# Kernel optimization log

Measured on AMD Instinct MI355X. Metric: run time of the kernel, lower is better.

Reference implementation:

```python
"""Hybrid YOCO-style decoder trunk (causal).

Layers 0..N_A-1 (self-decoder): RMSNorm -> native sparse attention (compressed-block, gathered
top-k selected-block and banded sliding-window branches, sigmoid-gated) -> residual; RMSNorm -> SwiGLU -> residual.
One shared K/V (per dilation group) is projected from RMSNorm of the stream after the last A layer.
Layers N_A..DEPTH-1 (cross-decoder): RMSNorm -> own queries, dilated sliding-window attention over the shared
K/V with three (window, dilation) head groups merged by softmax-denominator weights -> residual; SwiGLU -> residual.
A single T5 relative-position bias table (32 buckets x 16 heads) is added to every attention logit.
Input x: (BATCH, SEQ, D_MODEL) float32. Output: (BATCH, SEQ, D_MODEL).
"""
import math
import jax, jax.numpy as jnp
from jax import lax

D_MODEL = 1024
BATCH = 32
SEQ = 2048
DEPTH = 2

N_A_LAYERS = (DEPTH + 1) // 2
N_B_LAYERS = DEPTH - N_A_LAYERS
HEAD_DIM = 64
N_HEADS = D_MODEL // HEAD_DIM
N_KV = 4
GQA_R = N_HEADS // N_KV
KV_DIM = N_KV * HEAD_DIM
NUM_BUCKETS = 32
MAX_DISTANCE = 2048
CMP_BLOCK = 32
CMP_STRIDE = 16
CMP_HIDDEN = 256
SEL_BLOCK = 64
SEL_TOPN = 8
SEL_Q_CHUNK = 16
FORCE_BONUS = 100.0
WIN = 256
BAND_BLOCK = 128
DILATIONS = ((128, 1), (512, 4), (2048, 16))
N_DIL = len(DILATIONS)
FFN_HIDDEN = -(-8 * D_MODEL // (3 * 256)) * 256
RMS_EPS = 1e-6
NEG_INF = -1e30
A_IN_DIM = D_MODEL + 6 * KV_DIM + 3 * N_HEADS
B_Q_DIM = N_DIL * D_MODEL
SHARED_KV_DIM = N_DIL * 2 * KV_DIM


def rmsnorm(x, g):
    x32 = x.astype(jnp.float32)
    y = x32 * lax.rsqrt(jnp.mean(x32 * x32, axis=-1, keepdims=True) + RMS_EPS)
    return (y * g.astype(jnp.float32)).astype(x.dtype)


def t5_bucket(dist):
    """Causal T5 bucket of distance q_pos - k_pos (>= 0): 16 exact, 16 log-spaced up to MAX_DISTANCE."""
    max_exact = NUM_BUCKETS // 2
    d = jnp.maximum(dist, 0)
    log_ratio = jnp.log(jnp.maximum(d, max_exact).astype(jnp.float32) / max_exact) / math.log(MAX_DISTANCE / max_exact)
    large = max_exact + (log_ratio * (NUM_BUCKETS - max_exact)).astype(jnp.int32)
    return jnp.where(d < max_exact, d, jnp.minimum(large, NUM_BUCKETS - 1))


def masked_softmax(s, mask):
    """Unnormalised masked softmax in float32: returns (exp-weights, denominator, row max)."""
    s = jnp.where(mask, s.astype(jnp.float32), NEG_INF)
    m = jnp.max(s, axis=-1, keepdims=True)
    p = jnp.where(mask, jnp.exp(s - m), 0.0)
    return p, jnp.sum(p, axis=-1, keepdims=True), m


def banded_attention(q, k, v, max_dist, dist_scale, rel_bias):
    """Causal banded attention: query i sees keys j with 0 <= i - j <= max_dist.
    q: (N, L, G, R, dh); k, v: (N, L, G, dh); L multiple of BAND_BLOCK.
    dist_scale converts index distance to token distance for the position bias.
    Returns out (N, L, G, R, dh) float32 and log-sum-exp (N, L, G, R)."""
    n, L, G, R, dh = q.shape
    nb = L // BAND_BLOCK
    n_prev = -(-max_dist // BAND_BLOCK)
    pad = n_prev * BAND_BLOCK
    kw_len = (n_prev + 1) * BAND_BLOCK

    def windows(t):
        tp = jnp.pad(t, ((0, 0), (pad, 0), (0, 0), (0, 0))).reshape(n, nb + n_prev, BAND_BLOCK, G, dh)
        return jnp.concatenate([tp[:, j:j + nb] for j in range(n_prev + 1)], axis=2)

    kw, vw = windows(k), windows(v)
    qb = q.reshape(n, nb, BAND_BLOCK, G, R, dh)
    s = jnp.einsum('nbqgrd,nbkgd->nbgrqk', qb, kw).astype(jnp.float32) * dh ** -0.5
    qi = jnp.arange(BAND_BLOCK)[:, None]
    ki = jnp.arange(kw_len)[None, :]
    dist = pad + qi - ki
    key_pos = jnp.arange(nb)[:, None, None] * BAND_BLOCK - pad + ki[None]
    mask = (dist >= 0) & (dist <= max_dist) & (key_pos >= 0)
    bias = rel_bias[t5_bucket(dist * dist_scale)].reshape(BAND_BLOCK, kw_len, G, R).transpose(2, 3, 0, 1)
    p, denom, m = masked_softmax(s + bias, mask[None, :, None, None])
    o = jnp.einsum('nbgrqk,nbkgd->nbqgrd', p, vw.astype(jnp.float32))
    o = o / denom[..., 0].transpose(0, 1, 4, 2, 3)[..., None]
    lse = (jnp.log(denom) + m)[..., 0].transpose(0, 1, 4, 2, 3).reshape(n, L, G, R)
    return o.reshape(n, L, G, R, dh), lse


def dilated_group_attention(q, k, v, dilation, window, rel_bias):
    """Query t attends t, t-d, t-2d, ..., t-window (keys gathered by stride d).
    q: (B, S, G, R, dh); k, v: (B, S, G, dh). Returns out (B,S,G,R,dh), lse (B,S,G,R)."""
    B, S = q.shape[:2]
    L = S // dilation
    Lp = -(-L // BAND_BLOCK) * BAND_BLOCK

    def to_sub(t):
        rest = t.shape[2:]
        t = t.reshape((B, L, dilation) + rest)
        t = jnp.moveaxis(t, 2, 1).reshape((B * dilation, L) + rest)
        return jnp.pad(t, ((0, 0), (0, Lp - L)) + ((0, 0),) * len(rest))

    def from_sub(t):
        rest = t.shape[2:]
        t = t[:, :L].reshape((B, dilation, L) + rest)
        return jnp.moveaxis(t, 1, 2).reshape((B, S) + rest)

    o, lse = banded_attention(to_sub(q), to_sub(k), to_sub(v), window // dilation, dilation, rel_bias)
    return from_sub(o), from_sub(lse)


def nsa_attention(h, w_in, b_gate, pe_k, w1_k, w2_k, pe_v, w1_v, w2_v, w_out, rel_bias):
    B, S, _ = h.shape
    proj = h @ w_in
    splits = [D_MODEL + i * KV_DIM for i in range(7)]
    q, kc, vc, ks, vs, kwn, vwn, gl = jnp.split(proj, splits, axis=-1)
    q = q.reshape(B, S, N_KV, GQA_R, HEAD_DIM)
    kvh = lambda t: t.reshape(B, S, N_KV, HEAD_DIM)
    scale = HEAD_DIM ** -0.5
    t_pos = jnp.arange(S)

    n_c = (S - CMP_BLOCK) // CMP_STRIDE + 1
    starts = jnp.arange(n_c) * CMP_STRIDE
    tok_idx = starts[:, None] + jnp.arange(CMP_BLOCK)[None, :]

    def compress(t, pe, w1, w2):
        blk = t[:, tok_idx] + pe[:, None, :]
        blk = jnp.moveaxis(blk, 3, 2).reshape(B, n_c, N_KV, CMP_BLOCK * HEAD_DIM)
        return jax.nn.gelu(blk @ w1) @ w2

    k_cmp = compress(kvh(kc), pe_k, w1_k, w2_k)
    v_cmp = compress(kvh(vc), pe_v, w1_v, w2_v)
    dist_c = t_pos[:, None] - (starts + CMP_BLOCK - 1)[None, :]
    bias_c = rel_bias[t5_bucket(dist_c)].reshape(S, n_c, N_KV, GQA_R).transpose(2, 3, 0, 1)
    s = jnp.einsum('bsgrd,bngd->bgrsn', q, k_cmp).astype(jnp.float32) * scale
    p, denom, _ = masked_softmax(s + bias_c, dist_c >= 0)
    p_cmp = p / jnp.maximum(denom, 1e-30)
    o_cmp = jnp.einsum('bgrsn,bngd->bsgrd', p_cmp, v_cmp.astype(jnp.float32))

    n_sel = S // SEL_BLOCK
    top_n = min(SEL_TOPN, n_sel)
    ci = jnp.arange(n_c)[:, None] * CMP_STRIDE
    sj = jnp.arange(n_sel)[None, :] * SEL_BLOCK
    overlap = ((ci < sj + SEL_BLOCK) & (ci + CMP_BLOCK > sj)).astype(jnp.float32)
    imp = jnp.einsum('bgrsn,nj->bgsj', p_cmp, overlap)
    blk_j = jnp.arange(n_sel)[None, :]
    cur = (t_pos // SEL_BLOCK)[:, None]
    forced = (blk_j == 0) | (blk_j == cur) | (blk_j == cur - 1)
    score = jnp.where(forced, imp + FORCE_BONUS, jnp.where(blk_j <= cur, imp, -1.0))
    _, sel_idx = lax.top_k(score, top_n)

    k_blocks = kvh(ks).reshape(B, n_sel, SEL_BLOCK, N_KV, HEAD_DIM).transpose(0, 3, 1, 2, 4)
    v_blocks = kvh(vs).reshape(B, n_sel, SEL_BLOCK, N_KV, HEAD_DIM).transpose(0, 3, 1, 2, 4)
    n_chunk = S // SEL_Q_CHUNK
    q_ch = jnp.moveaxis(q.reshape(B, n_chunk, SEL_Q_CHUNK, N_KV, GQA_R, HEAD_DIM), 1, 0)
    idx_ch = jnp.moveaxis(sel_idx.reshape(B, N_KV, n_chunk, SEL_Q_CHUNK, top_n), 2, 0)
    c0 = jnp.arange(n_chunk) * SEL_Q_CHUNK
    b_ix = jnp.arange(B)[:, None, None, None]
    g_ix = jnp.arange(N_KV)[None, :, None, None]
    rb_g = rel_bias.reshape(NUM_BUCKETS, N_KV, GQA_R).transpose(1, 0, 2)
    n_keys = top_n * SEL_BLOCK

    def sel_chunk(args):
        qc, ic, start = args
        kg = k_blocks[b_ix, g_ix, ic].reshape(B, N_KV, SEL_Q_CHUNK, n_keys, HEAD_DIM)
        vg = v_blocks[b_ix, g_ix, ic].reshape(B, N_KV, SEL_Q_CHUNK, n_keys, HEAD_DIM)
        kpos = (ic[..., None] * SEL_BLOCK + jnp.arange(SEL_BLOCK)).reshape(B, N_KV, SEL_Q_CHUNK, n_keys)
        dist = (start + jnp.arange(SEL_Q_CHUNK))[:, None] - kpos
        bias = jnp.moveaxis(rb_g[g_ix, t5_bucket(dist)], -1, 3)
        s_sel = jnp.einsum('bcgrd,bgckd->bgcrk', qc, kg).astype(jnp.float32) * scale + bias
        p_sel, den, _ = masked_softmax(s_sel, (dist >= 0)[:, :, :, None, :])
        return jnp.einsum('bgcrk,bgckd->bcgrd', p_sel / jnp.maximum(den, 1e-30), vg.astype(jnp.float32))

    o_sel = jnp.moveaxis(lax.map(sel_chunk, (q_ch, idx_ch, c0)), 0, 1).reshape(B, S, N_KV, GQA_R, HEAD_DIM)

    o_win, _ = banded_attention(q, kvh(kwn), kvh(vwn), WIN - 1, 1, rel_bias)

    g = jax.nn.sigmoid((gl + b_gate).astype(jnp.float32)).reshape(B, S, N_KV, GQA_R, 3)
    o = g[..., 0:1] * o_cmp + g[..., 1:2] * o_sel + g[..., 2:3] * o_win
    return o.reshape(B, S, D_MODEL).astype(h.dtype) @ w_out


def dilated_attention(h, w_q, k_shared, v_shared, w_out, rel_bias):
    B, S, _ = h.shape
    q = (h @ w_q).reshape(B, S, N_DIL, N_KV, GQA_R, HEAD_DIM)
    outs, lses = [], []
    for gi, (window, dilation) in enumerate(DILATIONS):
        o, lse = dilated_group_attention(q[:, :, gi], k_shared[:, :, gi], v_shared[:, :, gi], dilation, window, rel_bias)
        outs.append(o)
        lses.append(lse)
    alpha = jax.nn.softmax(jnp.stack(lses, axis=-1), axis=-1)
    o = jnp.einsum('bsgrdi,bsgri->bsgrd', jnp.stack(outs, axis=-1), alpha)
    return o.reshape(B, S, D_MODEL).astype(h.dtype) @ w_out


def swiglu(h, w_up, w_down):
    a, b = jnp.split(h @ w_up, 2, axis=-1)
    return (jax.nn.silu(a) * b) @ w_down


def setup_inputs(seed: int = 0) -> dict:
    key = jax.random.key(seed)
    ks = jax.random.split(key, 20)
    f32 = jnp.float32
    nrm = lambda k, shape, s: s * jax.random.normal(k, shape, f32)
    w = lambda k, shape, fan_in: jax.random.normal(k, shape, f32) * fan_in ** -0.5
    gain = lambda k, shape: 1.0 + 0.05 * jax.random.normal(k, shape, f32)
    cmp_in = CMP_BLOCK * HEAD_DIM
    return {
        "x": jax.random.normal(ks[0], (BATCH, SEQ, D_MODEL), f32),
        "rel_bias": nrm(ks[1], (NUM_BUCKETS, N_HEADS), 0.5),
        "norm_mix": gain(ks[2], (DEPTH, D_MODEL)),
        "norm_ffn": gain(ks[3], (DEPTH, D_MODEL)),
        "a_w_in": w(ks[4], (N_A_LAYERS, D_MODEL, A_IN_DIM), D_MODEL),
        "a_b_gate": nrm(ks[5], (N_A_LAYERS, 3 * N_HEADS), 0.1),
        "a_pe_k": nrm(ks[6], (N_A_LAYERS, CMP_BLOCK, HEAD_DIM), 0.1),
        "a_w1_k": w(ks[7], (N_A_LAYERS, cmp_in, CMP_HIDDEN), cmp_in),
        "a_w2_k": w(ks[8], (N_A_LAYERS, CMP_HIDDEN, HEAD_DIM), CMP_HIDDEN),
        "a_pe_v": nrm(ks[9], (N_A_LAYERS, CMP_BLOCK, HEAD_DIM), 0.1),
        "a_w1_v": w(ks[10], (N_A_LAYERS, cmp_in, CMP_HIDDEN), cmp_in),
        "a_w2_v": w(ks[11], (N_A_LAYERS, CMP_HIDDEN, HEAD_DIM), CMP_HIDDEN),
        "a_w_out": w(ks[12], (N_A_LAYERS, D_MODEL, D_MODEL), D_MODEL),
        "kv_norm": gain(ks[13], (D_MODEL,)),
        "kv_w": w(ks[14], (D_MODEL, SHARED_KV_DIM), D_MODEL),
        "b_w_q": w(ks[15], (N_B_LAYERS, D_MODEL, B_Q_DIM), D_MODEL),
        "b_w_out": w(ks[16], (N_B_LAYERS, D_MODEL, D_MODEL), D_MODEL),
        "ffn_w_up": w(ks[17], (DEPTH, D_MODEL, 2 * FFN_HIDDEN), D_MODEL),
        "ffn_w_down": w(ks[18], (DEPTH, FFN_HIDDEN, D_MODEL), FFN_HIDDEN),
        "final_norm": gain(ks[19], (D_MODEL,)),
    }


def reference(x, rel_bias, norm_mix, norm_ffn, a_w_in, a_b_gate, a_pe_k, a_w1_k, a_w2_k, a_pe_v, a_w1_v, a_w2_v,
              a_w_out, kv_norm, kv_w, b_w_q, b_w_out, ffn_w_up, ffn_w_down, final_norm):
    B, S, _ = x.shape
    k_shared = v_shared = None
    for layer in range(DEPTH):
        h = rmsnorm(x, norm_mix[layer])
        if layer < N_A_LAYERS:
            i = layer
            mix = nsa_attention(h, a_w_in[i], a_b_gate[i], a_pe_k[i], a_w1_k[i], a_w2_k[i],
                                a_pe_v[i], a_w1_v[i], a_w2_v[i], a_w_out[i], rel_bias)
        else:
            if layer == N_A_LAYERS:
                kv = (rmsnorm(x, kv_norm) @ kv_w).reshape(B, S, N_DIL, 2, N_KV, HEAD_DIM)
                k_shared, v_shared = kv[:, :, :, 0], kv[:, :, :, 1]
            j = layer - N_A_LAYERS
            mix = dilated_attention(h, b_w_q[j], k_shared, v_shared, b_w_out[j], rel_bias)
        x = x + mix.astype(x.dtype)
        x = x + swiglu(rmsnorm(x, norm_ffn[layer]), ffn_w_up[layer], ffn_w_down[layer]).astype(x.dtype)
    return rmsnorm(x, final_norm)
```

## Files before the change

### kernel.hip

```cpp
#include <hip/hip_runtime.h>
#include <hip/hip_cooperative_groups.h>
#include <cstdio>
namespace cg = cooperative_groups;

#define LAS __attribute__((address_space(3)))
typedef unsigned short bf16_t;
typedef short bf16x8 __attribute__((ext_vector_type(8)));
typedef float f32x4 __attribute__((ext_vector_type(4)));
typedef float f32x16 __attribute__((ext_vector_type(16)));
typedef unsigned u32x4 __attribute__((ext_vector_type(4)));
typedef unsigned u32x2 __attribute__((ext_vector_type(2)));
typedef unsigned long long u64;

constexpr int T_TOK = 65536, DM = 1024, SEQ = 2048, FFH = 2816;
constexpr size_t MiB = 1ull << 20;
constexpr size_t OFF_WIN = 0, OFF_WOUTA = 6 * MiB, OFF_WUP0 = 8 * MiB, OFF_WUP1 = 19 * MiB, OFF_WDN0 = 30 * MiB, OFF_WDN1 = 36 * MiB,
                 OFF_WQKVB = 42 * MiB, OFF_WOUTB = 51 * MiB, OFF_W1 = 53 * MiB  , OFF_W2 = 55 * MiB  ,
                 OFF_BIASP = 55 * MiB + 128 * 1024, OFF_KCMP = 56 * MiB, OFF_VCMPT = 58 * MiB, OFF_GATE = 60 * MiB, OFF_H = 72 * MiB,
                 OFF_O = 200 * MiB, OFF_BIG = 328 * MiB, WS_NEED = 1024 * MiB;
constexpr size_t OFF_QA = OFF_BIG, OFF_BRA = OFF_BIG + 128 * MiB  , OFF_ACT = OFF_BIG,
                 OFF_QB = OFF_BIG, OFF_KVB = OFF_BIG + 384 * MiB  , OFF_G1 = OFF_O;
constexpr int LDS_STAGE = 131072, LDS_NEG = 132608  , LDS_LUT = 133120, LDS_BIAS = LDS_LUT + 2048, LDS_TOTAL = LDS_BIAS + 2048;
constexpr float LOG2E = 1.4426950408889634f;
constexpr float SC2 = 0.125f * LOG2E;

struct Params { const float* in[20]; float* out; unsigned char* ws; };

__device__ __forceinline__ unsigned cvt_pk_bf16(float lo, float hi) { unsigned r; asm volatile("v_cvt_pk_bf16_f32 %0, %1, %2" : "=v"(r) : "v"(lo), "v"(hi)); return r; }
__device__ __forceinline__ bf16_t f2bf(float f) { return (bf16_t)(cvt_pk_bf16(f, 0.f) & 0xffffu); }
__device__ __forceinline__ u32x4 pack8(f32x4 a, f32x4 b) { u32x4 o; o.x = cvt_pk_bf16(a[0], a[1]); o.y = cvt_pk_bf16(a[2], a[3]); o.z = cvt_pk_bf16(b[0], b[1]); o.w = cvt_pk_bf16(b[2], b[3]); return o; }
__device__ __forceinline__ float fexp2(float x) { return __builtin_amdgcn_exp2f(x); }
__device__ __forceinline__ float frcp(float x) { return __builtin_amdgcn_rcpf(x); }
__device__ __forceinline__ float sigmoidf_(float x) { return frcp(1.f + fexp2(-x * LOG2E)); }
__device__ __forceinline__ float wave_sum(float v) {
#pragma unroll
    for (int o = 1; o < 64; o <<= 1) v += __shfl_xor(v, o);
    return v;
}
__device__ __forceinline__ f32x16 mfma32(bf16x8 a, bf16x8 b, f32x16 c) { return __builtin_amdgcn_mfma_f32_32x32x16_bf16(a, b, c, 0, 0, 0); }
#define LDS_WAIT() asm volatile("s_waitcnt lgkmcnt(0)" ::: "memory")

namespace pg8 {
constexpr int BM = 256, BK = 64, HALF = 128, HTB = HALF * BK * 2, NXCD = 8, WGM = 8;
__device__ __forceinline__ int lds_byte(int r, int c) { const int st = (r >> 4) * 2 + (c >> 5), rr = r & 15, cc = c & 31, ob = rr * 64 + cc * 2; return st * 1024 + (ob ^ (((ob >> 9) & 1) << 5)); }
__device__ __forceinline__ void stage_rc(int b, int& R, int& C) { const int st = b / 1024, sb = b % 1024, swz = sb ^ (((sb >> 9) & 1) << 5); R = (st >> 1) * 16 + swz / 64; C = (st & 1) * 32 + (swz % 64) / 2; }
__device__ __forceinline__ int perm32(int rho) { const int n = rho >> 4, i = rho & 15; return 8 * (i >> 2) + 4 * n + (i & 3); }
struct Unit { int pm, pn; };
struct Gemm { const char* A; const char* Bt; int K; int lda; int amode; size_t a_pn_step; };
struct StaticOrder {
    int nM, nN, nwg, G, c;
    __device__ void init(int nM_, int nN_, int G_, int c_) { nM = nM_; nN = nN_; nwg = nM * nN; G = G_; c = c_; }
    __device__ bool next(int i, Unit& u) const {
        const long L = (long)i * G + c; if (L >= nwg) return false;
        int wgid = (int)L; { const int q = nwg / NXCD, r = nwg % NXCD, xcd = wgid % NXCD, off = wgid / NXCD; wgid = (xcd < r ? xcd * (q + 1) : r * (q + 1) + (xcd - r) * q) + off; }
        const int nig = WGM * nN, gid = wgid / nig, fm = gid * WGM, gsz = (nM - fm) < WGM ? (nM - fm) : WGM;
        u.pm = fm + ((wgid % nig) % gsz); u.pn = (wgid % nig) / gsz; return true;
    }
};

template <class Epi>
__device__ __forceinline__ void gemm_phase(LAS unsigned char* lds, const Gemm g, const StaticOrder& S, const Epi& E) {
    const int tid = threadIdx.x, wid = __builtin_amdgcn_readfirstlane(tid >> 6), lane = tid & 63, wr = wid >> 2, wc = wid & 3, fr = lane & 15, fq = lane >> 4;
    const int K = g.K, nt = K / BK;
    unsigned voffA[2], voffB[2];
#pragma unroll
    for (int i = 0; i < 2; ++i) { int R, C; stage_rc(tid * 16 + i * 8192, R, C); const int Rb = (R & ~31) + perm32(R & 31);
        voffA[i] = g.amode ? (unsigned)((R >> 2) * 8192 + (R & 3) * 128 + C * 2) : (unsigned)(R * g.lda + C) * 2u;
        voffB[i] = (unsigned)(Rb * K + C) * 2u; }
    const size_t kstepA = g.amode ? 512 : (size_t)(BK * 2), kstepB = (size_t)(BK * 2);
    const size_t hstepA = g.amode ? (size_t)262144 : (size_t)HALF * g.lda * 2, hstepB = (size_t)HALF * K * 2;
    const size_t tstepA = 2 * hstepA, tstepB = 2 * hstepB;
    const unsigned ldsw = (unsigned)wid * 1024u;
    const int aoff = lds_byte(wr * 64 + fr, fq * 8), boff = lds_byte(wc * 32 + fr, fq * 8);
#define PG8_SA(b, h) (((b) * 2 + (h)) * HTB)
#define PG8_SB(b, h) ((4 + (b) * 2 + (h)) * HTB)
#define PG8_STAGE(bufoff, gbase, voff) do { _Pragma("unroll") for (int _i = 0; _i < 2; ++_i) \
        __builtin_amdgcn_global_load_lds((const unsigned*)((const char*)(gbase) + (voff)[_i]), (LAS unsigned*)(lds + (bufoff) + ldsw + _i * 8192), 16, 0, 0); } while (0)
#define PG8_LDA(dst, b, h) do { _Pragma("unroll") for (int m = 0; m < 4; ++m) _Pragma("unroll") for (int k = 0; k < 2; ++k) dst[m][k] = *(const LAS bf16x8*)(lds + PG8_SA(b, h) + aoff + m * 2048 + k * 1024); } while (0)
#define PG8_LDB(dst, b, h) do { _Pragma("unroll") for (int n = 0; n < 2; ++n) _Pragma("unroll") for (int k = 0; k < 2; ++k) dst[n][k] = *(const LAS bf16x8*)(lds + PG8_SB(b, h) + boff + n * 2048 + k * 1024); } while (0)
#define PG8_MMA(ai, bj, At, Bt) do { __builtin_amdgcn_s_setprio(1); _Pragma("unroll") for (int m = 0; m < 4; ++m) _Pragma("unroll") for (int n = 0; n < 2; ++n) _Pragma("unroll") for (int k = 0; k < 2; ++k) \
        acc[ai][bj][m][n] = __builtin_amdgcn_mfma_f32_16x16x32_bf16(Bt[n][k], At[m][k], acc[ai][bj][m][n], 0, 0, 0); __builtin_amdgcn_s_setprio(0); } while (0)
#define PG8_WAIT_V(n) asm volatile("s_waitcnt vmcnt(" #n ")" ::: "memory")
#define PG8_WAIT_L(n) asm volatile("s_waitcnt lgkmcnt(" #n ")" ::: "memory")
#define PG8_BAR __builtin_amdgcn_s_barrier()
#define PG8_SCHED __builtin_amdgcn_sched_barrier(0)
    Unit cur, nxt; int ui = 0;
    if (!S.next(0, cur)) return;
    f32x4 acc[2][2][4][2];
#pragma unroll
    for (int a = 0; a < 2; ++a)
#pragma unroll
        for (int b = 0; b < 2; ++b)
#pragma unroll
            for (int m = 0; m < 4; ++m)
#pragma unroll
                for (int n = 0; n < 2; ++n) acc[a][b][m][n] = (f32x4){0.f, 0.f, 0.f, 0.f};
    bf16x8 At[4][2], B0[2][2], B1[2][2];
    const char* cA = g.A + (size_t)cur.pm * tstepA + (size_t)cur.pn * g.a_pn_step; const char* cB = g.Bt + (size_t)cur.pn * tstepB;
    PG8_STAGE(PG8_SB(0, 0), cB, voffB); PG8_STAGE(PG8_SA(0, 0), cA, voffA); PG8_STAGE(PG8_SB(0, 1), cB + hstepB, voffB); PG8_STAGE(PG8_SA(0, 1), cA + hstepA, voffA);
    if (wr == 1) PG8_BAR;
    PG8_WAIT_V(4); PG8_BAR;
    PG8_STAGE(PG8_SB(1, 0), cB + kstepB, voffB); PG8_STAGE(PG8_SA(1, 0), cA + kstepA, voffA); PG8_STAGE(PG8_SB(1, 1), cB + hstepB + kstepB, voffB);
    PG8_WAIT_V(6); PG8_BAR;
    for (;;) {
        const bool has_next = S.next(ui + 1, nxt);
        const char* nA = has_next ? g.A + (size_t)nxt.pm * tstepA + (size_t)nxt.pn * g.a_pn_step : cA; const char* nB = has_next ? g.Bt + (size_t)nxt.pn * tstepB : cB;
        for (int t = 0; t < nt; t += 2) {
            const bool last = (t == nt - 2);
            const char* a1 = cA + (size_t)(t + 1) * kstepA;
            const char* a2 = last ? nA : cA + (size_t)(t + 2) * kstepA; const char* b2 = last ? nB : cB + (size_t)(t + 2) * kstepB;
            const char* a3 = a2 + kstepA; const char* b3 = b2 + kstepB;
            PG8_LDB(B0, 0, 0); PG8_SCHED; PG8_LDA(At, 0, 0); PG8_STAGE(PG8_SA(1, 1), a1 + hstepA, voffA);
            PG8_WAIT_L(8); PG8_BAR; PG8_WAIT_L(0); PG8_MMA(0, 0, At, B0); PG8_BAR; PG8_SCHED;
            PG8_LDB(B1, 0, 1); PG8_STAGE(PG8_SB(0, 0), b2, voffB);
            PG8_BAR; PG8_WAIT_L(0); PG8_MMA(0, 1, At, B1); PG8_BAR;
            PG8_LDA(At, 0, 1); PG8_STAGE(PG8_SA(0, 0), a2, voffA);
            PG8_BAR; PG8_WAIT_L(0); PG8_MMA(1, 0, At, B0); PG8_BAR; PG8_SCHED;
            PG8_STAGE(PG8_SB(0, 1), b2 + hstepB, voffB);
            PG8_WAIT_V(6); PG8_BAR; PG8_MMA(1, 1, At, B1); PG8_BAR;
            PG8_LDB(B0, 1, 0); PG8_SCHED; PG8_LDA(At, 1, 0); PG8_STAGE(PG8_SA(0, 1), a2 + hstepA, voffA);
            PG8_WAIT_L(8); PG8_BAR; PG8_WAIT_L(0); PG8_MMA(0, 0, At, B0); PG8_BAR; PG8_SCHED;
            PG8_LDB(B1, 1, 1); PG8_STAGE(PG8_SB(1, 0), b3, voffB);
            PG8_BAR; PG8_WAIT_L(0); PG8_MMA(0, 1, At, B1); PG8_BAR;
            PG8_LDA(At, 1, 1); PG8_STAGE(PG8_SA(1, 0), a3, voffA);
            PG8_BAR; PG8_WAIT_L(0); PG8_MMA(1, 0, At, B0); PG8_BAR; PG8_SCHED;
            PG8_STAGE(PG8_SB(1, 1), b3 + hstepB, voffB);
            PG8_WAIT_V(6); PG8_BAR; PG8_MMA(1, 1, At, B1); PG8_BAR;
        }
        E(acc, cur, wr, wc, fr, fq);
        if (!has_next) break;
#pragma unroll
        for (int a = 0; a < 2; ++a)
#pragma unroll
            for (int b = 0; b < 2; ++b)
#pragma unroll
                for (int m = 0; m < 4; ++m)
#pragma unroll
                    for (int n = 0; n < 2; ++n) acc[a][b][m][n] = (f32x4){0.f, 0.f, 0.f, 0.f};
        cur = nxt; cA = nA; cB = nB; ++ui;
    }
    PG8_WAIT_V(0);
    if (wr == 0) PG8_BAR;
    PG8_BAR;
#undef PG8_SA
#undef PG8_SB
#undef PG8_STAGE
#undef PG8_LDA
#undef PG8_LDB
#undef PG8_MMA
#undef PG8_WAIT_V
#undef PG8_WAIT_L
#undef PG8_BAR
#undef PG8_SCHED
}
}
using pg8::Unit;
typedef f32x4 Acc[2][2][4][2];

#define OPAQUE(v) asm volatile("" : "+v"(v))
struct EpiWin {
    unsigned char* ws; const float* b_gate;
    __device__ __forceinline__ void operator()(const Acc& acc, const Unit& u, int wr, int wc, int fr, int fq) const {
        const int pn = u.pn; const unsigned rl = wr * 64 + fr, cw = wc * 32 + 8 * fq; const size_t rowt = (size_t)u.pm * 256;
        if (pn < 4) {
            unsigned char* base = ws + OFF_QA + (rowt * 1024 + pn * 256) * 2; unsigned lo = (rl * 1024 + cw) * 2; OPAQUE(lo);
#pragma unroll
            for (int ai = 0; ai < 2; ++ai)
#pragma unroll
                for (int m = 0; m < 4; ++m)
#pragma unroll
                    for (int bj = 0; bj < 2; ++bj) *(u32x4*)(base + (lo + (unsigned)(((ai * 128 + m * 16) * 1024 + bj * 128) * 2))) = pack8(acc[ai][bj][m][0], acc[ai][bj][m][1]);
        } else if (pn < 10) {
            const int br = pn - 4;
            const int b = u.pm >> 3, tb = (u.pm & 7) * 8;
            if (br == 3 || br == 5) {
                unsigned char* base = ws + OFF_BRA + (size_t)br * 32 * MiB + ((size_t)b * 4 * 2048 * 64 + (size_t)tb * 2048) * 2;
                unsigned lo = ((cw >> 6) * 2048 * 64 + ((wr * 4 + ((cw & 63) >> 5)) * 128 + ((fr >> 2) & 1) * 32 + (cw & 31)) * 8 + ((fr >> 3) << 2) + (fr & 3)) * 2; OPAQUE(lo);
#pragma unroll
                for (int ai = 0; ai < 2; ++ai)
#pragma unroll
                    for (int m = 0; m < 4; ++m)
#pragma unroll
                        for (int bj = 0; bj < 2; ++bj) { const f32x4 v0 = acc[ai][bj][m][0], v1 = acc[ai][bj][m][1];
                            const unsigned co = (unsigned)((bj * 2 * 2048 * 64 + (((ai * 4 + (m >> 1)) * 4 + (m & 1)) * 64) * 8) * 2);
#pragma unroll
                            for (int e = 0; e < 4; ++e) { *(bf16_t*)(base + (lo + co + (unsigned)(e * 16))) = f2bf(v0[e]); *(bf16_t*)(base + (lo + co + (unsigned)((e + 4) * 16))) = f2bf(v1[e]); } }
            } else if (br == 2 || br == 4) {
                unsigned char* base = ws + OFF_BRA + (size_t)br * 32 * MiB + ((size_t)b * 4 * 2048 * 64 + (size_t)tb * 2048) * 2;
                unsigned lo = ((cw >> 6) * 2048 * 64 + ((wr * 8 + ((cw & 63) >> 4)) * 64 + ((cw >> 3) & 1) * 32 + fr) * 8) * 2; OPAQUE(lo);
#pragma unroll
                for (int ai = 0; ai < 2; ++ai)
#pragma unroll
                    for (int m = 0; m < 4; ++m)
#pragma unroll
                        for (int bj = 0; bj < 2; ++bj) *(u32x4*)(base + (lo + (unsigned)((bj * 2 * 2048 * 64 + ((ai * 4 + (m >> 1)) * 4 * 64 + (m & 1) * 16) * 8) * 2))) = pack8(acc[ai][bj][m][0], acc[ai][bj][m][1]);
            } else {
                unsigned char* base = ws + OFF_BRA + (size_t)br * 32 * MiB + rowt * 256 * 2; unsigned lo = (rl * 256 + cw) * 2; OPAQUE(lo);
#pragma unroll
                for (int ai = 0; ai < 2; ++ai)
#pragma unroll
                    for (int m = 0; m < 4; ++m)
#pragma unroll
                        for (int bj = 0; bj < 2; ++bj) *(u32x4*)(base + (lo + (unsigned)(((ai * 128 + m * 16) * 256 + bj * 128) * 2))) = pack8(acc[ai][bj][m][0], acc[ai][bj][m][1]);
            }
        } else {
            if (cw < 48) {
                unsigned char* base = ws + OFF_GATE + rowt * 48 * 4; unsigned lo = (rl * 48 + cw) * 4; OPAQUE(lo);
                float bg[8];
#pragma unroll
                for (int e = 0; e < 8; ++e) bg[e] = (cw + e < 48) ? b_gate[cw + e] : 0.f;
#pragma unroll
                for (int ai = 0; ai < 2; ++ai)
#pragma unroll
                    for (int m = 0; m < 4; ++m) { const f32x4 v0 = acc[ai][0][m][0], v1 = acc[ai][0][m][1];
#pragma unroll
                        for (int e = 0; e < 4; ++e) { if (cw + e < 48) *(float*)(base + (lo + (unsigned)(((ai * 128 + m * 16) * 48 + e) * 4))) = sigmoidf_(v0[e] + bg[e]);
                            if (cw + 4 + e < 48) *(float*)(base + (lo + (unsigned)(((ai * 128 + m * 16) * 48 + e + 4) * 4))) = sigmoidf_(v1[e] + bg[4 + e]); } }
            }
        }
    }
};
struct EpiQKVB {
    unsigned char* ws;
    __device__ __forceinline__ void operator()(const Acc& acc, const Unit& u, int wr, int wc, int fr, int fq) const {
        const int pn = u.pn; const unsigned rl = wr * 64 + fr, cw = wc * 32 + 8 * fq; const size_t rowt = (size_t)u.pm * 256;
        if (pn < 12) {
            unsigned char* base = ws + OFF_QB + (rowt * 3072 + pn * 256) * 2; unsigned lo = (rl * 3072 + cw) * 2; OPAQUE(lo);
#pragma unroll
            for (int ai = 0; ai < 2; ++ai)
#pragma unroll
                for (int m = 0; m < 4; ++m)
#pragma unroll
                    for (int bj = 0; bj < 2; ++bj) *(u32x4*)(base + (lo + (unsigned)(((ai * 128 + m * 16) * 3072 + bj * 128) * 2))) = pack8(acc[ai][bj][m][0], acc[ai][bj][m][1]);
        } else {
            const int idx = pn - 12, gi = idx >> 1, isV = idx & 1, dsh = 2 * gi, lsh = 11 - dsh, b = u.pm >> 3, sb = ((u.pm & 7) * 256) >> dsh;
            unsigned posl = ((rl & ((1u << dsh) - 1u)) << lsh) + (rl >> dsh) + sb; OPAQUE(posl);
            unsigned char* base = ws + OFF_KVB + (size_t)idx * 32 * MiB + ((size_t)b * 4 * 2048 * 64) * 2;
            if (isV) {
                unsigned lo = ((cw >> 6) * 2048 * 64 + (((cw & 63) >> 5) * 128 + (cw & 31)) * 8) * 2; OPAQUE(lo);
#pragma unroll
                for (int ai = 0; ai < 2; ++ai)
#pragma unroll
                    for (int m = 0; m < 4; ++m) { const unsigned p = posl + (unsigned)((ai * 128 + m * 16) >> dsh), kk = p & 31u, k16 = kk & 15u;
                        const unsigned po = (((p >> 5) * 4 + (kk >> 4)) * 64 + ((k16 >> 2) & 1u) * 32) * 16 + (((k16 >> 3) << 2) + (k16 & 3u)) * 2;
#pragma unroll
                        for (int bj = 0; bj < 2; ++bj) { const f32x4 v0 = acc[ai][bj][m][0], v1 = acc[ai][bj][m][1];
#pragma unroll
                            for (int e = 0; e < 4; ++e) { *(bf16_t*)(base + (lo + po + (unsigned)(bj * 2 * 2048 * 64 * 2 + e * 16))) = f2bf(v0[e]);
                                *(bf16_t*)(base + (lo + po + (unsigned)(bj * 2 * 2048 * 64 * 2 + (e + 4) * 16))) = f2bf(v1[e]); } } }
            } else {
                unsigned lo = ((cw >> 6) * 2048 * 64 + (((cw & 63) >> 4) * 64 + ((cw >> 3) & 1) * 32) * 8) * 2; OPAQUE(lo);
#pragma unroll
                for (int ai = 0; ai < 2; ++ai)
#pragma unroll
                    for (int m = 0; m < 4; ++m) { const unsigned p = posl + (unsigned)((ai * 128 + m * 16) >> dsh), po = ((p >> 5) * 256 + (p & 31u)) * 16;
#pragma unroll
                        for (int bj = 0; bj < 2; ++bj) *(u32x4*)(base + (lo + po + (unsigned)(bj * 2 * 2048 * 64 * 2))) = pack8(acc[ai][bj][m][0], acc[ai][bj][m][1]); }
            }
        }
    }
};
struct EpiResid {
    const float* xin; float* xout;
    __device__ __forceinline__ void operator()(const Acc& acc, const Unit& u, int wr, int wc, int fr, int fq) const {
        const unsigned rl = wr * 64 + fr, cw = wc * 32 + 8 * fq; const size_t t0 = ((size_t)u.pm * 256 * 1024 + u.pn * 256) * 4;
        const unsigned char* bi = (const unsigned char*)xin + t0; unsigned char* bo = (unsigned char*)xout + t0; unsigned lo = (rl * 1024 + cw) * 4; OPAQUE(lo);
#pragma unroll
        for (int ai = 0; ai < 2; ++ai)
#pragma unroll
            for (int m = 0; m < 4; ++m)
#pragma unroll
                for (int bj = 0; bj < 2; ++bj) { const unsigned o = lo + (unsigned)(((ai * 128 + m * 16) * 1024 + bj * 128) * 4);
                    const f32x4 a = *(const f32x4*)(bi + o), c = *(const f32x4*)(bi + o + 16);
                    *(f32x4*)(bo + o) = a + acc[ai][bj][m][0]; *(f32x4*)(bo + o + 16) = c + acc[ai][bj][m][1]; }
    }
};
struct EpiSwiglu {
    unsigned char* act;
    __device__ __forceinline__ void operator()(const Acc& acc, const Unit& u, int wr, int wc, int fr, int fq) const {
        const unsigned rl = wr * 64 + fr, cw = wc * 32 + 8 * fq; unsigned char* base = act + ((size_t)u.pm * 256 * FFH + u.pn * 128) * 2; unsigned lo = (rl * FFH + cw) * 2; OPAQUE(lo);
#pragma unroll
        for (int ai = 0; ai < 2; ++ai)
#pragma unroll
            for (int m = 0; m < 4; ++m) { f32x4 h0, h1;
#pragma unroll
                for (int e = 0; e < 4; ++e) { const float a0 = acc[ai][0][m][0][e], a1 = acc[ai][0][m][1][e];
                    h0[e] = a0 * sigmoidf_(a0) * acc[ai][1][m][0][e]; h1[e] = a1 * sigmoidf_(a1) * acc[ai][1][m][1][e]; }
                *(u32x4*)(base + (lo + (unsigned)((ai * 128 + m * 16) * FFH * 2))) = pack8(h0, h1); }
    }
};
struct EpiCmp1 {
    unsigned char* ws;
    __device__ __forceinline__ void operator()(const Acc& acc, const Unit& u, int wr, int wc, int fr, int fq) const {
        const int kv = u.pn; const unsigned rl = wr * 64 + fr, cw = wc * 32 + 8 * fq;
        unsigned char* base = ws + OFF_G1 + (((size_t)kv * 16384 + (size_t)u.pm * 256) * 256) * 2; unsigned lo = (rl * 256 + cw) * 2; OPAQUE(lo);
        const unsigned char* bp = ws + OFF_BIASP + (size_t)kv * 8 * 256 * 4; unsigned blo = cw * 4; OPAQUE(blo);
#pragma unroll
        for (int bj = 0; bj < 2; ++bj) {
            float bias[8];
#pragma unroll
            for (int e = 0; e < 8; ++e) { float sb = 0.f;
#pragma unroll
                for (int q = 0; q < 8; ++q) sb += *(const float*)(bp + (blo + (unsigned)((q * 256 + bj * 128 + e) * 4))); bias[e] = sb; }
#pragma unroll
            for (int ai = 0; ai < 2; ++ai)
#pragma unroll
                for (int m = 0; m < 4; ++m) { f32x4 h0, h1;
#pragma unroll
                    for (int e = 0; e < 4; ++e) {
                        const float x0 = acc[ai][bj][m][0][e] + bias[e], x1 = acc[ai][bj][m][1][e] + bias[4 + e];
                        const float u0 = 0.7978845608028654f * (x0 + 0.044715f * x0 * x0 * x0), u1 = 0.7978845608028654f * (x1 + 0.044715f * x1 * x1 * x1);
                        h0[e] = x0 * sigmoidf_(2.f * u0); h1[e] = x1 * sigmoidf_(2.f * u1); }
                    *(u32x4*)(base + (lo + (unsigned)(((ai * 128 + m * 16) * 256 + bj * 128) * 2))) = pack8(h0, h1); }
        }
    }
};

__device__ __forceinline__ void conv_weight(const float* W, int K, int N, const float* gain, bf16_t* WT, int row_off, int mode, LAS float* scr, int gw, int NGW, int lane) {
    const int nnb = (N + 31) / 32, nitems = (K / 64) * nnb;
    for (int item = gw; item < nitems; item += NGW) {
        const int kb = item / nnb, nb = item % nnb, k0 = 64 * kb, n0 = 32 * nb;
#pragma unroll 8
        for (int i = 0; i < 32; ++i) { const int kk = 2 * i + (lane >> 5), n = n0 + (lane & 31);
            float v = (n < N) ? W[(size_t)(k0 + kk) * N + n] : 0.f; if (gain) v *= gain[k0 + kk]; scr[kk * 33 + (lane & 31)] = v; }
        LDS_WAIT();
        int dr0 = row_off + n0;
        if (mode == 1) dr0 = (n0 < FFH) ? ((n0 >> 7) * 256 + (n0 & 127)) : ((((n0 - FFH) >> 7) * 256) + 128 + ((n0 - FFH) & 127));
        const int c = lane & 7;
#pragma unroll
        for (int j = 0; j < 4; ++j) { const int nn = (lane >> 3) + 8 * j; const LAS float* s = scr + (8 * c) * 33 + nn;
            u32x4 o; o.x = cvt_pk_bf16(s[0 * 33], s[1 * 33]); o.y = cvt_pk_bf16(s[2 * 33], s[3 * 33]); o.z = cvt_pk_bf16(s[4 * 33], s[5 * 33]); o.w = cvt_pk_bf16(s[6 * 33], s[7 * 33]);
            if (n0 + nn < N) *(u32x4*)(WT + (size_t)(dr0 + nn) * K + k0 + 8 * c) = o; }
        LDS_WAIT();
    }
}
__device__ __forceinline__ void norm_rows(const float* x, bf16_t* h, int gw, int NGW, int lane) {
    for (int row = gw; row < T_TOK; row += NGW) {
        const f32x4* xr = (const f32x4*)(x + (size_t)row * DM) + lane; f32x4 v[4]; float s = 0.f;
#pragma unroll
        for (int j = 0; j < 4; ++j) { v[j] = xr[64 * j]; s += (v[j][0] * v[j][0] + v[j][1] * v[j][1]) + (v[j][2] * v[j][2] + v[j][3] * v[j][3]); }
        const float r = 1.f / sqrtf(wave_sum(s) * (1.f / DM) + 1e-6f);
        u32x2* o = (u32x2*)(h + (size_t)row * DM) + lane;
#pragma unroll
        for (int j = 0; j < 4; ++j) { u32x2 w; w.x = cvt_pk_bf16(v[j][0] * r, v[j][1] * r); w.y = cvt_pk_bf16(v[j][2] * r, v[j][3] * r); o[64 * j] = w; }
    }
}
__device__ __forceinline__ void final_norm_rows(float* x, const float* gain, int gw, int NGW, int lane) {
    f32x4 gv[4];
#pragma unroll
    for (int j = 0; j < 4; ++j) gv[j] = ((const f32x4*)gain)[lane + 64 * j];
    for (int row = gw; row < T_TOK; row += NGW) {
        f32x4* xr = (f32x4*)(x + (size_t)row * DM) + lane; f32x4 v[4]; float s = 0.f;
#pragma unroll
        for (int j = 0; j < 4; ++j) { v[j] = xr[64 * j]; s += (v[j][0] * v[j][0] + v[j][1] * v[j][1]) + (v[j][2] * v[j][2] + v[j][3] * v[j][3]); }
        const float r = 1.f / sqrtf(wave_sum(s) * (1.f / DM) + 1e-6f);
#pragma unroll
        for (int j = 0; j < 4; ++j) xr[64 * j] = v[j] * r * gv[j];
    }
}

struct SoftState { float m, l; f32x16 o0, o1; };
struct KFrag { bf16x8 k0, k1, k2, k3; };
__device__ __forceinline__ bf16x8 ld_v8(const char* p) { const u64 lo = *(const u64*)p, hi = *(const u64*)(p + 16); u32x4 t; t.x = (unsigned)lo; t.y = (unsigned)(lo >> 32); t.z = (unsigned)hi; t.w = (unsigned)(hi >> 32); return __builtin_bit_cast(bf16x8, t); }
__device__ __forceinline__ bf16x8 pk_lo(const f32x16& p) { u32x4 t; t.x = cvt_pk_bf16(p[0], p[1]); t.y = cvt_pk_bf16(p[2], p[3]); t.z = cvt_pk_bf16(p[4], p[5]); t.w = cvt_pk_bf16(p[6], p[7]); return __builtin_bit_cast(bf16x8, t); }
__device__ __forceinline__ bf16x8 pk_hi(const f32x16& p) { u32x4 t; t.x = cvt_pk_bf16(p[8], p[9]); t.y = cvt_pk_bf16(p[10], p[11]); t.z = cvt_pk_bf16(p[12], p[13]); t.w = cvt_pk_bf16(p[14], p[15]); return __builtin_bit_cast(bf16x8, t); }
__device__ __forceinline__ void load_k(KFrag& f, const char* kp) { f.k0 = *(const bf16x8*)kp; f.k1 = *(const bf16x8*)(kp + 1024); f.k2 = *(const bf16x8*)(kp + 2048); f.k3 = *(const bf16x8*)(kp + 3072); }
__device__ __forceinline__ void tile_compute(SoftState& st, const bf16x8 (&qf)[4], const KFrag& f, const char* vp, const LAS unsigned char* lds, unsigned vb, int dist0, int max_dist, bool masked) {
    const bf16x8 v00 = *(const bf16x8*)vp, v01 = *(const bf16x8*)(vp + 1024), v10 = *(const bf16x8*)(vp + 2048), v11 = *(const bf16x8*)(vp + 3072);
    f32x16 s = {0.f, 0.f, 0.f, 0.f, 0.f, 0.f, 0.f, 0.f, 0.f, 0.f, 0.f, 0.f, 0.f, 0.f, 0.f, 0.f};
    s = mfma32(f.k0, qf[0], s); s = mfma32(f.k1, qf[1], s); s = mfma32(f.k2, qf[2], s); s = mfma32(f.k3, qf[3], s);
    f32x16 t;
#pragma unroll
    for (int i = 0; i < 16; ++i) t[i] = s[i] * SC2 + *(const LAS float*)(lds + vb + 4 * (27 - ((i & 3) + 8 * (i >> 2))));
    if (masked) {
#pragma unroll
        for (int i = 0; i < 16; ++i) t[i] = ((unsigned)(dist0 - ((i & 3) + 8 * (i >> 2))) <= (unsigned)max_dist) ? t[i] : -__builtin_inff();
    }
    float mx = fmaxf(fmaxf(fmaxf(t[0], t[1]), fmaxf(t[2], t[3])), fmaxf(fmaxf(t[4], t[5]), fmaxf(t[6], t[7])));
    mx = fmaxf(mx, fmaxf(fmaxf(fmaxf(t[8], t[9]), fmaxf(t[10], t[11])), fmaxf(fmaxf(t[12], t[13]), fmaxf(t[14], t[15]))));
    mx = fmaxf(mx, __shfl_xor(mx, 32));
    if (__builtin_amdgcn_ballot_w64(mx > st.m) != 0ull) { const float mnew = fmaxf(mx, st.m), alpha = fexp2(st.m - mnew); st.l *= alpha; st.o0 *= alpha; st.o1 *= alpha; st.m = mnew; }
    float ls = 0.f;
#pragma unroll
    for (int i = 0; i < 16; ++i) { t[i] = fexp2(t[i] - st.m); ls += t[i]; }
    st.l += ls;
    const bf16x8 pb0 = pk_lo(t), pb1 = pk_hi(t);
    st.o0 = mfma32(v00, pb0, st.o0); st.o0 = mfma32(v01, pb1, st.o0); st.o1 = mfma32(v10, pb0, st.o1); st.o1 = mfma32(v11, pb1, st.o1);
}
__device__ __forceinline__ void soft_init(SoftState& st) { st.m = -1e30f; st.l = 0.f;
#pragma unroll
    for (int i = 0; i < 16; ++i) { st.o0[i] = 0.f; st.o1[i] = 0.f; } }

__device__ __forceinline__ void run_range(SoftState& st, const bf16x8 (&qf)[4], const char* Kl, const char* Vl, int kt_lo, int kt_hi,
                                          int qpos, int qmin, int qmax, int max_dist, unsigned tb_head, const LAS unsigned char* lds, int h) {
    KFrag A, B;
    load_k(A, Kl + (size_t)kt_lo * 4096);
#pragma unroll 1
    for (int kt = kt_lo; kt <= kt_hi; ++kt) {
        if (kt + 1 <= kt_hi) load_k(B, Kl + (size_t)(kt + 1) * 4096);
        const int kbase = 32 * kt, dist0 = qpos - kbase - 4 * h; const unsigned vb = tb_head + (unsigned)(4 * (dist0 - 27));
        const bool masked = !(qmin - kbase - 31 >= 0 && qmax - kbase <= max_dist);
        tile_compute(st, qf, A, Vl + (size_t)kt * 4096, lds, vb, dist0, max_dist, masked);
        A = B;
    }
}

constexpr int ATT_TAB = 1024  , ATT_HS_A = 2056  , ATT_HS_B = 136  , ATT_NEG = LDS_NEG;

__device__ __forceinline__ void phaseA_attn(unsigned char* ws, LAS unsigned char* lds, int gw, int NGW, int lane) {
    const int r = lane & 31, h = lane >> 5, tk = r >> 2, rr = r & 3;
    const LAS unsigned char* lut = lds + LDS_LUT; const LAS float* bias2 = (const LAS float*)(lds + LDS_BIAS);
    { LAS float* tab = (LAS float*)(lds + ATT_TAB);
      for (int i = threadIdx.x; i < 16 * ATT_HS_A; i += 512) { const int hd = i / ATT_HS_A, d = i - hd * ATT_HS_A; tab[i] = d < 2048 ? bias2[(int)lut[d] * 16 + hd] : 0.f; }
      if (threadIdx.x < 256) ((LAS float*)lds)[threadIdx.x] = 0.f;
      if (threadIdx.x < 64) ((LAS float*)(lds + ATT_NEG))[threadIdx.x] = -__builtin_inff();
      __syncthreads(); }
    for (int item = gw; item < 32768; item += NGW) {
        const int bg = item >> 8, ti = ((item & 255) + 16 * (item >> 11)) & 255, b = bg >> 2, g = bg & 3, s0 = ti * 8, s = s0 + tk, head = g * 4 + rr, cur = s0 >> 6;
        const size_t tok = (size_t)b * 2048 + s;
        const LAS float* bias2h = bias2 + head;
        const unsigned tb_head = (unsigned)(ATT_TAB + head * ATT_HS_A * 4);
        bf16x8 qf[4];
        { const char* qp = (const char*)ws + OFF_QA + (tok * 1024 + head * 64 + 8 * h) * 2;
#pragma unroll
          for (int ks = 0; ks < 4; ++ks) qf[ks] = *(const bf16x8*)(qp + 32 * ks); }
        const float* gp = (const float*)(ws + OFF_GATE) + tok * 48 + head * 3; const float g_cmp = gp[0], g_sel = gp[1], g_win = gp[2];
        unsigned tp[16]; unsigned sel;
        {
            const char* Kc = (const char*)ws + OFF_KCMP + (size_t)bg * 128 * 128; const char* Vc = (const char*)ws + OFF_VCMPT + (size_t)bg * 64 * 256;
            f32x16 sc[4];
#pragma unroll
            for (int c = 0; c < 4; ++c) { const char* kp = Kc + (32 * c + r) * 128 + 16 * h; f32x16 a = {0.f, 0.f, 0.f, 0.f, 0.f, 0.f, 0.f, 0.f, 0.f, 0.f, 0.f, 0.f, 0.f, 0.f, 0.f, 0.f};
#pragma unroll
                for (int ks = 0; ks < 4; ++ks) a = mfma32(*(const bf16x8*)(kp + 32 * ks), qf[ks], a); sc[c] = a; }
            __builtin_amdgcn_sched_barrier(0);
            float mx = -1e30f;
#pragma unroll
            for (int c = 0; c < 4; ++c)
#pragma unroll
                for (int i = 0; i < 16; ++i) { const int n = 32 * c + (i & 3) + 8 * (i >> 2) + 4 * h, dist = s - 16 * n - 31; const bool valid = dist >= 0; const int idx = dist < 0 ? 0 : dist;
                    const float t = valid ? sc[c][i] * SC2 + bias2h[(int)lut[idx] * 16] : -1e30f; sc[c][i] = t; mx = fmaxf(mx, t); }
            mx = fmaxf(mx, __shfl_xor(mx, 32)); float l = 0.f;
#pragma unroll
            for (int c = 0; c < 4; ++c)
#pragma unroll
                for (int i = 0; i < 16; ++i) { const float pv = sc[c][i] > -1e29f ? fexp2(sc[c][i] - mx) : 0.f; sc[c][i] = pv; l += pv; }
            l += __shfl_xor(l, 32); const float inv = 1.f / fmaxf(l, 1e-30f);
#pragma unroll
            for (int c = 0; c < 4; ++c) sc[c] *= inv;
            __builtin_amdgcn_sched_barrier(0);
            f32x16 oc0 = {0.f, 0.f, 0.f, 0.f, 0.f, 0.f, 0.f, 0.f, 0.f, 0.f, 0.f, 0.f, 0.f, 0.f, 0.f, 0.f}, oc1 = oc0;
#pragma unroll
            for (int c = 0; c < 4; ++c) { const bf16x8 pb0 = pk_lo(sc[c]), pb1 = pk_hi(sc[c]); const char* vp0 = Vc + r * 256 + (32 * c + 4 * h) * 2; const char* vp1 = vp0 + 32 * 256;
                oc0 = mfma32(ld_v8(vp0), pb0, oc0); oc0 = mfma32(ld_v8(vp0 + 32), pb1, oc0); oc1 = mfma32(ld_v8(vp1), pb0, oc1); oc1 = mfma32(ld_v8(vp1 + 32), pb1, oc1); }
            oc0 *= g_cmp; oc1 *= g_cmp;
#pragma unroll
            for (int q = 0; q < 8; ++q) { tp[q] = cvt_pk_bf16(oc0[2 * q], oc0[2 * q + 1]); tp[8 + q] = cvt_pk_bf16(oc1[2 * q], oc1[2 * q + 1]); }
            __builtin_amdgcn_sched_barrier(0);
            float own[16], oth[16], pl[16];
#pragma unroll
            for (int cgi = 0; cgi < 16; ++cgi) pl[cgi] = __shfl_xor(sc[cgi >> 2][4 * (cgi & 3) + 3], 32);
#pragma unroll
            for (int cgi = 0; cgi < 16; ++cgi) { const int c = cgi >> 2, q4 = 4 * (cgi & 3); float v = (sc[c][q4] + sc[c][q4 + 1]) + (sc[c][q4 + 2] + sc[c][q4 + 3]);
                const float prevh0 = cgi > 0 ? pl[cgi > 0 ? cgi - 1 : 0] : 0.f; v += h ? pl[cgi] : prevh0;
                v += __shfl_xor(v, 1); v += __shfl_xor(v, 2); own[cgi] = v; }
#pragma unroll
            for (int cgi = 0; cgi < 16; ++cgi) oth[cgi] = __shfl_xor(own[cgi], 32);
            __builtin_amdgcn_sched_barrier(0);
            float cand[32];
#pragma unroll
            for (int cgi = 0; cgi < 16; ++cgi) { const float ve = h ? oth[cgi] : own[cgi], vo = h ? own[cgi] : oth[cgi];
                cand[2 * cgi] = (2 * cgi >= 1 && 2 * cgi <= cur - 2) ? ve : -2.f; cand[2 * cgi + 1] = (2 * cgi + 1 <= cur - 2) ? vo : -2.f; }
            float prev = 3.0e38f;
#pragma unroll 1
            for (int round = 0; round < 5; ++round) { float best = -1.f;
#pragma unroll
                for (int j = 0; j < 32; ++j) { const float v = cand[j] < prev ? cand[j] : -2.f; best = fmaxf(best, v); }
                prev = best; }
            const float thr = fmaxf(prev, 0.f);
            sel = 1u | (1u << cur) | (cur > 0 ? (1u << (cur - 1)) : 0u);
#pragma unroll
            for (int j = 1; j < 32; ++j) sel |= (cand[j] >= thr) ? (1u << j) : 0u;
        }
        {
            unsigned um = sel; um |= __shfl_xor(um, 4); um |= __shfl_xor(um, 8); um |= __shfl_xor(um, 16); um = __builtin_amdgcn_readfirstlane(um);
            const char* Kl = (const char*)ws + OFF_BRA + 2 * 32 * MiB + (size_t)bg * 2048 * 128 + lane * 16;
            const char* Vl = (const char*)ws + OFF_BRA + 3 * 32 * MiB + (size_t)bg * 2048 * 128 + lane * 16;
            SoftState st; soft_init(st);
            KFrag A, B; int half = 0, kb = 64 * __builtin_ctz(um), kbn = 0; bool has;
            load_k(A, Kl + (size_t)kb * 128);
#pragma unroll 1
            for (;;) {
                if (half) um &= um - 1; half ^= 1; has = um != 0u; if (has) { kbn = 64 * __builtin_ctz(um) + 32 * half; load_k(B, Kl + (size_t)kbn * 128); }
                { const int jb = kb >> 6, dist0 = s - kb - 4 * h; const unsigned vb = ((sel >> jb) & 1u) ? tb_head + (unsigned)(4 * (dist0 - 27)) : (unsigned)ATT_NEG;
                  tile_compute(st, qf, A, Vl + (size_t)kb * 128, lds, vb, dist0, 1 << 20, jb >= cur); }
                if (!has) break; kb = kbn; A = B;
            }
            const float lt = st.l + __shfl_xor(st.l, 32), sc = g_sel / fmaxf(lt, 1e-30f);
#pragma unroll
            for (int q = 0; q < 8; ++q) { tp[q] = cvt_pk_bf16(__uint_as_float(tp[q] << 16) + st.o0[2 * q] * sc, __uint_as_float(tp[q] & 0xffff0000u) + st.o0[2 * q + 1] * sc);
                tp[8 + q] = cvt_pk_bf16(__uint_as_float(tp[8 + q] << 16) + st.o1[2 * q] * sc, __uint_as_float(tp[8 + q] & 0xffff0000u) + st.o1[2 * q + 1] * sc); }
        }
        {
            const char* Kl = (const char*)ws + OFF_BRA + 4 * 32 * MiB + (size_t)bg * 2048 * 128 + lane * 16;
            const char* Vl = (const char*)ws + OFF_BRA + 5 * 32 * MiB + (size_t)bg * 2048 * 128 + lane * 16;
            SoftState st; soft_init(st);
            const int lo = s0 - 255, kt_lo = lo < 0 ? 0 : (lo >> 5), kt_hi = (s0 + 7) >> 5;
            run_range(st, qf, Kl, Vl, kt_lo, kt_hi, s, s0, s0 + 7, 255, tb_head, lds, h);
            const float lt = st.l + __shfl_xor(st.l, 32), sc = g_win / fmaxf(lt, 1e-30f);
#pragma unroll
            for (int q = 0; q < 8; ++q) { tp[q] = cvt_pk_bf16(__uint_as_float(tp[q] << 16) + st.o0[2 * q] * sc, __uint_as_float(tp[q] & 0xffff0000u) + st.o0[2 * q + 1] * sc);
                tp[8 + q] = cvt_pk_bf16(__uint_as_float(tp[8 + q] << 16) + st.o1[2 * q] * sc, __uint_as_float(tp[8 + q] & 0xffff0000u) + st.o1[2 * q + 1] * sc); }
        }
        { unsigned char* op = ws + OFF_O + (tok * 1024 + head * 64 + 4 * h) * 2;
#pragma unroll
          for (int q = 0; q < 4; ++q) { u32x2 w; w.x = tp[2 * q]; w.y = tp[2 * q + 1]; *(u32x2*)(op + 16 * q) = w; u32x2 w2; w2.x = tp[8 + 2 * q]; w2.y = tp[8 + 2 * q + 1]; *(u32x2*)(op + 64 + 16 * q) = w2; } }
    }
}

__device__ __forceinline__ void phaseB_attn(unsigned char* ws, LAS unsigned char* lds, int gw, int NGW, int lane) {
    const int r = lane & 31, h = lane >> 5, tk = r >> 2, rr = r & 3;
    const LAS unsigned char* lut = lds + LDS_LUT; const LAS float* bias2 = (const LAS float*)(lds + LDS_BIAS);
    { LAS float* tab = (LAS float*)(lds + ATT_TAB);
      for (int i = threadIdx.x; i < 3 * 16 * ATT_HS_B; i += 512) { const int gh = i / ATT_HS_B, d = i - gh * ATT_HS_B, gi = gh >> 4, hd = gh & 15; int td = d << (2 * gi); td = td > 2047 ? 2047 : td;
          tab[i] = bias2[(int)lut[td] * 16 + hd]; }
      if (threadIdx.x < 256) ((LAS float*)lds)[threadIdx.x] = 0.f;
      __syncthreads(); }
    for (int item = gw; item < 32768; item += NGW) {
        const int bg = item >> 8, cc = (item >> 4) & 15, r16 = item & 15, b = bg >> 2, g = bg & 3, s0 = cc * 128 + r16, s = s0 + 16 * tk, head = g * 4 + rr;
        const size_t tok = (size_t)b * 2048 + s;
        SoftState st; soft_init(st);
#pragma unroll 1
        for (int gi = 0; gi < 3; ++gi) {
            const int dsh = 2 * gi, lsh = 11 - dsh, res = s0 & ((1 << dsh) - 1);
            bf16x8 qf[4];
            { const char* qp = (const char*)ws + OFF_QB + (tok * 3072 + gi * 1024 + head * 64 + 8 * h) * 2;
#pragma unroll
              for (int ks = 0; ks < 4; ++ks) qf[ks] = *(const bf16x8*)(qp + 32 * ks); }
            const char* Kl = (const char*)ws + OFF_KVB + (size_t)(gi * 2) * 32 * MiB + ((size_t)bg * 2048 + ((size_t)res << lsh)) * 128 + lane * 16;
            const char* Vl = (const char*)ws + OFF_KVB + (size_t)(gi * 2 + 1) * 32 * MiB + ((size_t)bg * 2048 + ((size_t)res << lsh)) * 128 + lane * 16;
            const int ql = s >> dsh, qmin = s0 >> dsh, qmax = (s0 + 112) >> dsh, ql_lo = qmin - 128, kt_lo = ql_lo < 0 ? 0 : (ql_lo >> 5), kt_hi = qmax >> 5;
            const unsigned tb_head = (unsigned)(ATT_TAB + (gi * 16 + head) * ATT_HS_B * 4);
            run_range(st, qf, Kl, Vl, kt_lo, kt_hi, ql, qmin, qmax, 128, tb_head, lds, h);
        }
        const float lt = st.l + __shfl_xor(st.l, 32), sc = 1.f / fmaxf(lt, 1e-30f);
        const f32x16 tot0 = st.o0 * sc, tot1 = st.o1 * sc;
        { unsigned char* op = ws + OFF_O + (tok * 1024 + head * 64 + 4 * h) * 2;
#pragma unroll
          for (int q = 0; q < 4; ++q) { u32x2 w; w.x = cvt_pk_bf16(tot0[4 * q], tot0[4 * q + 1]); w.y = cvt_pk_bf16(tot0[4 * q + 2], tot0[4 * q + 3]); *(u32x2*)(op + 16 * q) = w;
              u32x2 w2; w2.x = cvt_pk_bf16(tot1[4 * q], tot1[4 * q + 1]); w2.y = cvt_pk_bf16(tot1[4 * q + 2], tot1[4 * q + 3]); *(u32x2*)(op + 64 + 16 * q) = w2; } }
    }
}

__device__ __forceinline__ void phase_cmp2(unsigned char* ws, int gw, int NGW, int lane) {
    const int r = lane & 31, h = lane >> 5;
    for (int item = gw; item < 1024; item += NGW) {
        const int kv = item >> 9, rt = item & 511;
        const char* ap = (const char*)ws + OFF_G1 + (((size_t)kv * 16384 + rt * 32 + r) * 256 + 8 * h) * 2;
        const char* bp = (const char*)ws + OFF_W2 + (size_t)kv * 32768 + ((size_t)r * 256 + 8 * h) * 2;
        f32x16 a0 = {0.f, 0.f, 0.f, 0.f, 0.f, 0.f, 0.f, 0.f, 0.f, 0.f, 0.f, 0.f, 0.f, 0.f, 0.f, 0.f}, a1 = a0;
#pragma unroll
        for (int ks = 0; ks < 16; ++ks) { const bf16x8 a = *(const bf16x8*)(ap + 32 * ks);
            a0 = mfma32(a, *(const bf16x8*)(bp + 32 * ks), a0); a1 = mfma32(a, *(const bf16x8*)(bp + 32 * 256 * 2 + 32 * ks), a1); }
#pragma unroll
        for (int i = 0; i < 16; ++i) { const int row = rt * 32 + (i & 3) + 8 * (i >> 2) + 4 * h, gq = row & 3, n = (row >> 2) & 127, b = row >> 9, bgi = b * 4 + gq;
            if (kv == 0) { bf16_t* o = (bf16_t*)(ws + OFF_KCMP) + ((size_t)bgi * 128 + n) * 64; o[r] = f2bf(a0[i]); o[r + 32] = f2bf(a1[i]); }
            else { bf16_t* o = (bf16_t*)(ws + OFF_VCMPT) + (size_t)bgi * 64 * 128 + n; o[(size_t)r * 128] = f2bf(a0[i]); o[(size_t)(r + 32) * 128] = f2bf(a1[i]); } }
    }
}

__global__ __launch_bounds__(512, 2) void yoco_mega(Params p) {
    extern __shared__ __attribute__((aligned(16))) unsigned char shm[];
    cg::grid_group grid = cg::this_grid();
    LAS unsigned char* lds = (LAS unsigned char*)shm;
    const int tid = threadIdx.x, lane = tid & 63, wave = __builtin_amdgcn_readfirstlane(tid >> 6), gw = blockIdx.x * 8 + wave, NGW = gridDim.x * 8;
    unsigned char* ws = p.ws;
    const float* x_in = p.in[0];
    float* X = p.out;
    { LAS unsigned char* lut = lds + LDS_LUT; LAS float* bias2 = (LAS float*)(lds + LDS_BIAS);
      for (int d = tid; d < 2048; d += 512) { int bk = d; if (d >= 16) bk = 16 + (d >= 22) + (d >= 30) + (d >= 40) + (d >= 54) + (d >= 73) + (d >= 99) + (d >= 134) + (d >= 182) + (d >= 246) + (d >= 332) + (d >= 450) + (d >= 609) + (d >= 825) + (d >= 1117) + (d >= 1513); lut[d] = (unsigned char)bk; }
      bias2[tid] = p.in[1][tid] * LOG2E;
      __syncthreads(); }
    {
        LAS float* scr = (LAS float*)(lds + wave * 8448);
        const float* nm = p.in[2]; const float* nf = p.in[3];
        conv_weight(p.in[4], 1024, 2608, nm, (bf16_t*)(ws + OFF_WIN), 0, 0, scr, gw, NGW, lane);
        conv_weight(p.in[7], 2048, 256, nullptr, (bf16_t*)(ws + OFF_W1), 0, 0, scr, gw, NGW, lane);
        conv_weight(p.in[10], 2048, 256, nullptr, (bf16_t*)(ws + OFF_W1), 256, 0, scr, gw, NGW, lane);
        conv_weight(p.in[8], 256, 64, nullptr, (bf16_t*)(ws + OFF_W2), 0, 0, scr, gw, NGW, lane);
        conv_weight(p.in[11], 256, 64, nullptr, (bf16_t*)(ws + OFF_W2), 64, 0, scr, gw, NGW, lane);
        conv_weight(p.in[12], 1024, 1024, nullptr, (bf16_t*)(ws + OFF_WOUTA), 0, 0, scr, gw, NGW, lane);
        conv_weight(p.in[15], 1024, 3072, nm + 1024, (bf16_t*)(ws + OFF_WQKVB), 0, 0, scr, gw, NGW, lane);
        conv_weight(p.in[14], 1024, 1536, p.in[13], (bf16_t*)(ws + OFF_WQKVB), 3072, 0, scr, gw, NGW, lane);
        conv_weight(p.in[16], 1024, 1024, nullptr, (bf16_t*)(ws + OFF_WOUTB), 0, 0, scr, gw, NGW, lane);
        conv_weight(p.in[17], 1024, 5632, nf, (bf16_t*)(ws + OFF_WUP0), 0, 1, scr, gw, NGW, lane);
        conv_weight(p.in[17] + (size_t)1024 * 5632, 1024, 5632, nf + 1024, (bf16_t*)(ws + OFF_WUP1), 0, 1, scr, gw, NGW, lane);
        conv_weight(p.in[18], 2816, 1024, nullptr, (bf16_t*)(ws + OFF_WDN0), 0, 0, scr, gw, NGW, lane);
        conv_weight(p.in[18] + (size_t)2816 * 1024, 2816, 1024, nullptr, (bf16_t*)(ws + OFF_WDN1), 0, 0, scr, gw, NGW, lane);
        for (int item = gw; item < 64; item += NGW) { const int kv = item >> 5, ksl = (item >> 2) & 7, c = (item & 3) * 64 + lane;
            const float* pe = kv ? p.in[9] : p.in[6]; const float* w1 = kv ? p.in[10] : p.in[7]; float a = 0.f;
#pragma unroll 8
            for (int kk = ksl * 256; kk < ksl * 256 + 256; ++kk) a += pe[kk] * w1[(size_t)kk * 256 + c];
            ((float*)(ws + OFF_BIASP))[(kv * 8 + ksl) * 256 + c] = a; }
        norm_rows(x_in, (bf16_t*)(ws + OFF_H), gw, NGW, lane);
    }
    grid.sync();
    pg8::StaticOrder S;
    { pg8::Gemm g{(const char*)ws + OFF_H, (const char*)ws + OFF_WIN, 1024, 1024, 0, 0}; S.init(256, 11, gridDim.x, blockIdx.x); EpiWin E{ws, p.in[5]}; pg8::gemm_phase(lds, g, S, E); }
    grid.sync();
    { pg8::Gemm g{(const char*)ws + OFF_BRA, (const char*)ws + OFF_W1, 2048, 0, 1, 32 * MiB}; S.init(64, 2, gridDim.x, blockIdx.x); EpiCmp1 E{ws}; pg8::gemm_phase(lds, g, S, E); }
    grid.sync();
    phase_cmp2(ws, gw, NGW, lane);
    grid.sync();
    phaseA_attn(ws, lds, gw, NGW, lane);
    grid.sync();
    { pg8::Gemm g{(const char*)ws + OFF_O, (const char*)ws + OFF_WOUTA, 1024, 1024, 0, 0}; S.init(256, 4, gridDim.x, blockIdx.x); EpiResid E{x_in, X}; pg8::gemm_phase(lds, g, S, E); }
    grid.sync();
#define FFN_BLOCK(WUP, WDN) \
    norm_rows(X, (bf16_t*)(ws + OFF_H), gw, NGW, lane); \
    grid.sync(); \
    { pg8::Gemm g{(const char*)ws + OFF_H, (const char*)ws + (WUP), 1024, 1024, 0, 0}; S.init(256, 22, gridDim.x, blockIdx.x); EpiSwiglu E{ws + OFF_ACT}; pg8::gemm_phase(lds, g, S, E); } \
    grid.sync(); \
    { pg8::Gemm g{(const char*)ws + OFF_ACT, (const char*)ws + (WDN), 2816, 2816, 0, 0}; S.init(256, 4, gridDim.x, blockIdx.x); EpiResid E{X, X}; pg8::gemm_phase(lds, g, S, E); } \
    grid.sync();
    FFN_BLOCK(OFF_WUP0, OFF_WDN0)
    norm_rows(X, (bf16_t*)(ws + OFF_H), gw, NGW, lane);
    grid.sync();
    { pg8::Gemm g{(const char*)ws + OFF_H, (const char*)ws + OFF_WQKVB, 1024, 1024, 0, 0}; S.init(256, 18, gridDim.x, blockIdx.x); EpiQKVB E{ws}; pg8::gemm_phase(lds, g, S, E); }
    grid.sync();
    phaseB_attn(ws, lds, gw, NGW, lane);
    grid.sync();
    { pg8::Gemm g{(const char*)ws + OFF_O, (const char*)ws + OFF_WOUTB, 1024, 1024, 0, 0}; S.init(256, 4, gridDim.x, blockIdx.x); EpiResid E{X, X}; pg8::gemm_phase(lds, g, S, E); }
    grid.sync();
    FFN_BLOCK(OFF_WUP1, OFF_WDN1)
    final_norm_rows(X, p.in[19], gw, NGW, lane);
}

extern "C" void kernel_launch(void* const* d_in, const int* in_sizes, int n_in, void* d_out, int out_size, void* d_ws, size_t ws_size, hipStream_t stream) {
    static int grid_blocks = 0;
    if (grid_blocks == 0) {
        if (n_in != 20 || out_size != T_TOK * DM || ws_size < WS_NEED) { fprintf(stderr, "kernel_launch: unexpected shapes (n_in %d out %d ws %zu)\n", n_in, out_size, ws_size); grid_blocks = -1; return; }
        int dev = 0, cus = 0, per_cu = 0;
        hipGetDevice(&dev); hipDeviceGetAttribute(&cus, hipDeviceAttributeMultiprocessorCount, dev);
        if (hipFuncSetAttribute((const void*)yoco_mega, hipFuncAttributeMaxDynamicSharedMemorySize, LDS_TOTAL) != hipSuccess) { fprintf(stderr, "kernel_launch: hipFuncSetAttribute failed\n"); grid_blocks = -1; return; }
        if (hipOccupancyMaxActiveBlocksPerMultiprocessor(&per_cu, (const void*)yoco_mega, 512, LDS_TOTAL) != hipSuccess || per_cu < 1) { fprintf(stderr, "kernel_launch: occupancy query gave %d\n", per_cu); per_cu = 1; }
        (void)hipGetLastError();
        grid_blocks = cus * 1;
    }
    if (grid_blocks < 0) return;
    Params p{};
    for (int i = 0; i < 20; ++i) p.in[i] = (const float*)d_in[i];
    p.out = (float*)d_out; p.ws = (unsigned char*)d_ws;
    void* args[] = {&p};
    hipError_t e = hipLaunchCooperativeKernel((const void*)yoco_mega, dim3(grid_blocks), dim3(512), args, LDS_TOTAL, stream);
    if (e != hipSuccess) fprintf(stderr, "cooperative launch failed: %s (grid %d)\n", hipGetErrorString(e), grid_blocks);
}
```

Measured before the change: 5.990 ms.

## Fold RMSNorm scaling into GEMM epilogues and split V projections into swapped-operand GEMMs

The separate norm_rows passes are removed. The residual epilogues now write the bf16 cast of the stream plus per-row sum-of-squares partials, and the following GEMM epilogues apply the rsqrt row scale to the accumulators. The V-projection column tiles of the input and QKV GEMMs run as separate passes with swapped MFMA operands, so their transposed or dilated layouts can be written with wider stores. The compressed-branch bias precompute is also split into finer work items. This removes several grid-wide syncs and full-activation read/write passes, at the cost of more complex epilogues and possible rounding differences, since the norm scale is now applied after the bf16 matmul.

```diff
diff --git a/kernel.hip b/kernel.hip
--- a/kernel.hip
+++ b/kernel.hip
@@ -16,8 +16,9 @@
 constexpr size_t MiB = 1ull << 20;
 constexpr size_t OFF_WIN = 0, OFF_WOUTA = 6 * MiB, OFF_WUP0 = 8 * MiB, OFF_WUP1 = 19 * MiB, OFF_WDN0 = 30 * MiB, OFF_WDN1 = 36 * MiB,
                  OFF_WQKVB = 42 * MiB, OFF_WOUTB = 51 * MiB, OFF_W1 = 53 * MiB  , OFF_W2 = 55 * MiB  ,
-                 OFF_BIASP = 55 * MiB + 128 * 1024, OFF_KCMP = 56 * MiB, OFF_VCMPT = 58 * MiB, OFF_GATE = 60 * MiB, OFF_H = 72 * MiB,
-                 OFF_O = 200 * MiB, OFF_BIG = 328 * MiB, WS_NEED = 1024 * MiB;
+                 OFF_BIASP = 55 * MiB + 128 * 1024  , OFF_BIAS1 = 55 * MiB + 512 * 1024  , OFF_KCMP = 56 * MiB, OFF_VCMPT = 58 * MiB, OFF_GATE = 60 * MiB,
+                 OFF_SSQ = 330 * MiB + 600 * MiB  , OFF_H = 74 * MiB,
+                 OFF_O = 202 * MiB, OFF_BIG = 330 * MiB, WS_NEED = 1024 * MiB;
 constexpr size_t OFF_QA = OFF_BIG, OFF_BRA = OFF_BIG + 128 * MiB  , OFF_ACT = OFF_BIG,
                  OFF_QB = OFF_BIG, OFF_KVB = OFF_BIG + 384 * MiB  , OFF_G1 = OFF_O;
 constexpr int LDS_STAGE = 131072, LDS_NEG = 132608  , LDS_LUT = 133120, LDS_BIAS = LDS_LUT + 2048, LDS_TOTAL = LDS_BIAS + 2048;
@@ -48,23 +49,26 @@
 struct Unit { int pm, pn; };
 struct Gemm { const char* A; const char* Bt; int K; int lda; int amode; size_t a_pn_step; };
 struct StaticOrder {
-    int nM, nN, nwg, G, c;
-    __device__ void init(int nM_, int nN_, int G_, int c_) { nM = nM_; nN = nN_; nwg = nM * nN; G = G_; c = c_; }
+    int nM, nN, nwg, G, c, map;
+    __device__ void init(int nM_, int nN_, int G_, int c_, int map_ = 0) { nM = nM_; nN = nN_; nwg = nM * nN; G = G_; c = c_; map = map_; }
     __device__ bool next(int i, Unit& u) const {
         const long L = (long)i * G + c; if (L >= nwg) return false;
         int wgid = (int)L; { const int q = nwg / NXCD, r = nwg % NXCD, xcd = wgid % NXCD, off = wgid / NXCD; wgid = (xcd < r ? xcd * (q + 1) : r * (q + 1) + (xcd - r) * q) + off; }
         const int nig = WGM * nN, gid = wgid / nig, fm = gid * WGM, gsz = (nM - fm) < WGM ? (nM - fm) : WGM;
-        u.pm = fm + ((wgid % nig) % gsz); u.pn = (wgid % nig) / gsz; return true;
+        u.pm = fm + ((wgid % nig) % gsz); int pn = (wgid % nig) / gsz;
+        if (map == 1) pn = pn < 7 ? pn : (pn == 7 ? 8 : 10); else if (map == 2) pn = 7 + 2 * pn; else if (map == 3) pn = pn < 12 ? pn : 12 + 2 * (pn - 12); else if (map == 4) pn = 13 + 2 * pn;
+        u.pn = pn; return true;
     }
 };
 
-template <class Epi>
+template <bool SWAP = false, class Epi>
 __device__ __forceinline__ void gemm_phase(LAS unsigned char* lds, const Gemm g, const StaticOrder& S, const Epi& E) {
-    const int tid = threadIdx.x, wid = __builtin_amdgcn_readfirstlane(tid >> 6), lane = tid & 63, wr = wid >> 2, wc = wid & 3, fr = lane & 15, fq = lane >> 4;
+    int tid = threadIdx.x; asm volatile("" : "+v"(tid));
+    const int wid = __builtin_amdgcn_readfirstlane(tid >> 6), lane = tid & 63, wr = wid >> 2, wc = wid & 3, fr = lane & 15, fq = lane >> 4;
     const int K = g.K, nt = K / BK;
     unsigned voffA[2], voffB[2];
 #pragma unroll
-    for (int i = 0; i < 2; ++i) { int R, C; stage_rc(tid * 16 + i * 8192, R, C); const int Rb = (R & ~31) + perm32(R & 31);
+    for (int i = 0; i < 2; ++i) { int R, C; stage_rc(tid * 16 + i * 8192, R, C); const int Rb = SWAP ? R : (R & ~31) + perm32(R & 31);
         voffA[i] = g.amode ? (unsigned)((R >> 2) * 8192 + (R & 3) * 128 + C * 2) : (unsigned)(R * g.lda + C) * 2u;
         voffB[i] = (unsigned)(Rb * K + C) * 2u; }
     const size_t kstepA = g.amode ? 512 : (size_t)(BK * 2), kstepB = (size_t)(BK * 2);
@@ -79,7 +83,7 @@
 #define PG8_LDA(dst, b, h) do { _Pragma("unroll") for (int m = 0; m < 4; ++m) _Pragma("unroll") for (int k = 0; k < 2; ++k) dst[m][k] = *(const LAS bf16x8*)(lds + PG8_SA(b, h) + aoff + m * 2048 + k * 1024); } while (0)
 #define PG8_LDB(dst, b, h) do { _Pragma("unroll") for (int n = 0; n < 2; ++n) _Pragma("unroll") for (int k = 0; k < 2; ++k) dst[n][k] = *(const LAS bf16x8*)(lds + PG8_SB(b, h) + boff + n * 2048 + k * 1024); } while (0)
 #define PG8_MMA(ai, bj, At, Bt) do { __builtin_amdgcn_s_setprio(1); _Pragma("unroll") for (int m = 0; m < 4; ++m) _Pragma("unroll") for (int n = 0; n < 2; ++n) _Pragma("unroll") for (int k = 0; k < 2; ++k) \
-        acc[ai][bj][m][n] = __builtin_amdgcn_mfma_f32_16x16x32_bf16(Bt[n][k], At[m][k], acc[ai][bj][m][n], 0, 0, 0); __builtin_amdgcn_s_setprio(0); } while (0)
+        acc[ai][bj][m][n] = SWAP ? __builtin_amdgcn_mfma_f32_16x16x32_bf16(At[m][k], Bt[n][k], acc[ai][bj][m][n], 0, 0, 0) : __builtin_amdgcn_mfma_f32_16x16x32_bf16(Bt[n][k], At[m][k], acc[ai][bj][m][n], 0, 0, 0); __builtin_amdgcn_s_setprio(0); } while (0)
 #define PG8_WAIT_V(n) asm volatile("s_waitcnt vmcnt(" #n ")" ::: "memory")
 #define PG8_WAIT_L(n) asm volatile("s_waitcnt lgkmcnt(" #n ")" ::: "memory")
 #define PG8_BAR __builtin_amdgcn_s_barrier()
@@ -158,10 +162,23 @@
 typedef f32x4 Acc[2][2][4][2];
 
 #define OPAQUE(v) asm volatile("" : "+v"(v))
+__device__ __forceinline__ void load_row_rs(float (&rv)[2], const unsigned char* sp, int wr, int fr, int fq);
+__device__ __forceinline__ float row_rs(float ssq) { return 1.f / sqrtf(ssq * (1.f / DM) + 1e-6f); }
+__device__ __forceinline__ float row_rs16(const unsigned char* p) { const f32x4 a = *(const f32x4*)p, b = *(const f32x4*)(p + 16), c = *(const f32x4*)(p + 32), d = *(const f32x4*)(p + 48);
+    return row_rs(((a[0] + a[1]) + (a[2] + a[3])) + ((b[0] + b[1]) + (b[2] + b[3])) + ((c[0] + c[1]) + (c[2] + c[3])) + ((d[0] + d[1]) + (d[2] + d[3]))); }
+__device__ __forceinline__ void load_row_rs(float (&rv)[2], const unsigned char* sp, int wr, int fr, int fq) {
+    unsigned so = (unsigned)(wr * 64 + fq * 16 + fr) * 64u; OPAQUE(so);
+    rv[0] = row_rs16(sp + so); rv[1] = row_rs16(sp + (so + 128u * 64u));
+}
 struct EpiWin {
-    unsigned char* ws; const float* b_gate;
+    unsigned char* ws; const float* b_gate; const float* ssq;
     __device__ __forceinline__ void operator()(const Acc& acc, const Unit& u, int wr, int wc, int fr, int fq) const {
-        const int pn = u.pn; const unsigned rl = wr * 64 + fr, cw = wc * 32 + 8 * fq; const size_t rowt = (size_t)u.pm * 256;
+        const int pn = u.pn; unsigned rl = wr * 64 + fr, cw = wc * 32 + 8 * fq; OPAQUE(rl); OPAQUE(cw); const size_t rowt = (size_t)u.pm * 256;
+        float rs[2][4]; { float rv[2]; load_row_rs(rv, (const unsigned char*)(ssq + rowt * 16), wr, fr, fq);
+#pragma unroll
+            for (int ai = 0; ai < 2; ++ai)
+#pragma unroll
+                for (int m = 0; m < 4; ++m) rs[ai][m] = __shfl(rv[ai], m * 16 + fr); }
         if (pn < 4) {
             unsigned char* base = ws + OFF_QA + (rowt * 1024 + pn * 256) * 2; unsigned lo = (rl * 1024 + cw) * 2; OPAQUE(lo);
 #pragma unroll
@@ -169,23 +186,10 @@
 #pragma unroll
                 for (int m = 0; m < 4; ++m)
 #pragma unroll
-                    for (int bj = 0; bj < 2; ++bj) *(u32x4*)(base + (lo + (unsigned)(((ai * 128 + m * 16) * 1024 + bj * 128) * 2))) = pack8(acc[ai][bj][m][0], acc[ai][bj][m][1]);
+                    for (int bj = 0; bj < 2; ++bj) *(u32x4*)(base + (lo + (unsigned)(((ai * 128 + m * 16) * 1024 + bj * 128) * 2))) = pack8(acc[ai][bj][m][0] * rs[ai][m], acc[ai][bj][m][1] * rs[ai][m]);
         } else if (pn < 10) {
-            const int br = pn - 4;
-            const int b = u.pm >> 3, tb = (u.pm & 7) * 8;
-            if (br == 3 || br == 5) {
-                unsigned char* base = ws + OFF_BRA + (size_t)br * 32 * MiB + ((size_t)b * 4 * 2048 * 64 + (size_t)tb * 2048) * 2;
-                unsigned lo = ((cw >> 6) * 2048 * 64 + ((wr * 4 + ((cw & 63) >> 5)) * 128 + ((fr >> 2) & 1) * 32 + (cw & 31)) * 8 + ((fr >> 3) << 2) + (fr & 3)) * 2; OPAQUE(lo);
-#pragma unroll
-                for (int ai = 0; ai < 2; ++ai)
-#pragma unroll
-                    for (int m = 0; m < 4; ++m)
-#pragma unroll
-                        for (int bj = 0; bj < 2; ++bj) { const f32x4 v0 = acc[ai][bj][m][0], v1 = acc[ai][bj][m][1];
-                            const unsigned co = (unsigned)((bj * 2 * 2048 * 64 + (((ai * 4 + (m >> 1)) * 4 + (m & 1)) * 64) * 8) * 2);
-#pragma unroll
-                            for (int e = 0; e < 4; ++e) { *(bf16_t*)(base + (lo + co + (unsigned)(e * 16))) = f2bf(v0[e]); *(bf16_t*)(base + (lo + co + (unsigned)((e + 4) * 16))) = f2bf(v1[e]); } }
-            } else if (br == 2 || br == 4) {
+            const int br = pn - 4; const int b = u.pm >> 3, tb = (u.pm & 7) * 8;
+            if (br == 2 || br == 4) {
                 unsigned char* base = ws + OFF_BRA + (size_t)br * 32 * MiB + ((size_t)b * 4 * 2048 * 64 + (size_t)tb * 2048) * 2;
                 unsigned lo = ((cw >> 6) * 2048 * 64 + ((wr * 8 + ((cw & 63) >> 4)) * 64 + ((cw >> 3) & 1) * 32 + fr) * 8) * 2; OPAQUE(lo);
 #pragma unroll
@@ -193,7 +197,7 @@
 #pragma unroll
                     for (int m = 0; m < 4; ++m)
 #pragma unroll
-                        for (int bj = 0; bj < 2; ++bj) *(u32x4*)(base + (lo + (unsigned)((bj * 2 * 2048 * 64 + ((ai * 4 + (m >> 1)) * 4 * 64 + (m & 1) * 16) * 8) * 2))) = pack8(acc[ai][bj][m][0], acc[ai][bj][m][1]);
+                        for (int bj = 0; bj < 2; ++bj) *(u32x4*)(base + (lo + (unsigned)((bj * 2 * 2048 * 64 + ((ai * 4 + (m >> 1)) * 4 * 64 + (m & 1) * 16) * 8) * 2))) = pack8(acc[ai][bj][m][0] * rs[ai][m], acc[ai][bj][m][1] * rs[ai][m]);
             } else {
                 unsigned char* base = ws + OFF_BRA + (size_t)br * 32 * MiB + rowt * 256 * 2; unsigned lo = (rl * 256 + cw) * 2; OPAQUE(lo);
 #pragma unroll
@@ -201,7 +205,7 @@
 #pragma unroll
                     for (int m = 0; m < 4; ++m)
 #pragma unroll
-                        for (int bj = 0; bj < 2; ++bj) *(u32x4*)(base + (lo + (unsigned)(((ai * 128 + m * 16) * 256 + bj * 128) * 2))) = pack8(acc[ai][bj][m][0], acc[ai][bj][m][1]);
+                        for (int bj = 0; bj < 2; ++bj) *(u32x4*)(base + (lo + (unsigned)(((ai * 128 + m * 16) * 256 + bj * 128) * 2))) = pack8(acc[ai][bj][m][0] * rs[ai][m], acc[ai][bj][m][1] * rs[ai][m]);
             }
         } else {
             if (cw < 48) {
@@ -212,7 +216,7 @@
 #pragma unroll
                 for (int ai = 0; ai < 2; ++ai)
 #pragma unroll
-                    for (int m = 0; m < 4; ++m) { const f32x4 v0 = acc[ai][0][m][0], v1 = acc[ai][0][m][1];
+                    for (int m = 0; m < 4; ++m) { const f32x4 v0 = acc[ai][0][m][0] * rs[ai][m], v1 = acc[ai][0][m][1] * rs[ai][m];
 #pragma unroll
                         for (int e = 0; e < 4; ++e) { if (cw + e < 48) *(float*)(base + (lo + (unsigned)(((ai * 128 + m * 16) * 48 + e) * 4))) = sigmoidf_(v0[e] + bg[e]);
                             if (cw + 4 + e < 48) *(float*)(base + (lo + (unsigned)(((ai * 128 + m * 16) * 48 + e + 4) * 4))) = sigmoidf_(v1[e] + bg[4 + e]); } }
@@ -220,10 +224,61 @@
         }
     }
 };
+template <int LAYER>
+struct EpiV {
+    unsigned char* ws; const float* ssq;
+    __device__ __forceinline__ void operator()(const Acc& acc, const Unit& u, int wr, int wc, int fr, int fq) const {
+        const int pn = u.pn, b = u.pm >> 3; const size_t rowt = (size_t)u.pm * 256;
+        const int idx = LAYER ? pn - 12 : 0, dsh = LAYER ? 2 * (idx >> 1) : 0, lsh = 11 - dsh;
+        unsigned char* base = ws + (LAYER ? OFF_KVB + (size_t)idx * 32 * MiB : OFF_BRA + (size_t)(pn - 4) * 32 * MiB) + ((size_t)b * 4 * 2048 * 64) * 2;
+        unsigned lo = ((wc >> 1) * 2048 * 64 + ((wc & 1) * 128 + fr) * 8) * 2; OPAQUE(lo);
+        f32x4 rsv[2][4]; { float rv[2]; load_row_rs(rv, (const unsigned char*)(ssq + rowt * 16), wr, fr, fq);
+#pragma unroll
+        for (int ai = 0; ai < 2; ++ai)
+#pragma unroll
+            for (int m = 0; m < 4; ++m)
+#pragma unroll
+                for (int j = 0; j < 4; ++j) rsv[ai][m][j] = __shfl(rv[ai], m * 16 + 4 * fq + j); }
+        if (dsh == 0) {
+            const unsigned tb = (u.pm & 7) * 8;
+            unsigned lk = (((tb + wr * 2) * 4) * 64 + (fq & 1) * 32) * 16 + (fq >> 1) * 8; OPAQUE(lk);
+#pragma unroll
+            for (int ai = 0; ai < 2; ++ai)
+#pragma unroll
+                for (int m = 0; m < 4; ++m) { const f32x4 rs = rsv[ai][m];
+#pragma unroll
+                    for (int bj = 0; bj < 2; ++bj)
+#pragma unroll
+                        for (int n = 0; n < 2; ++n) { const f32x4 v = acc[ai][bj][m][n] * rs; u32x2 w; w.x = cvt_pk_bf16(v[0], v[1]); w.y = cvt_pk_bf16(v[2], v[3]);
+                            *(u32x2*)(base + (lo + lk + (unsigned)((bj * 2 * 2048 * 64 + ((((ai * 4 + (m >> 1)) * 4 + (m & 1)) * 64) + 16 * n) * 8) * 2))) = w; }
+                    __builtin_amdgcn_sched_barrier(0); }
+        } else {
+            const unsigned sb = ((u.pm & 7) * 256) >> dsh; unsigned slb = wr * 64 + 4 * fq; OPAQUE(slb);
+#pragma unroll
+            for (int ai = 0; ai < 2; ++ai)
+#pragma unroll
+                for (int m = 0; m < 4; ++m) {
+#pragma unroll
+                    for (int j = 0; j < 4; ++j) { const float rs = rsv[ai][m][j]; const unsigned sl = slb + (unsigned)(ai * 128 + m * 16 + j);
+                        const unsigned p = ((sl & ((1u << dsh) - 1u)) << lsh) + (sl >> dsh) + sb, kk = p & 31u, k16 = kk & 15u;
+                        const unsigned po = (((p >> 5) * 4 + (kk >> 4)) * 64 + ((k16 >> 2) & 1u) * 32) * 16 + (((k16 >> 3) << 2) + (k16 & 3u)) * 2;
+#pragma unroll
+                        for (int bj = 0; bj < 2; ++bj)
+#pragma unroll
+                            for (int n = 0; n < 2; ++n) *(bf16_t*)(base + (lo + po + (unsigned)((bj * 2 * 2048 * 64 + 16 * n * 8) * 2))) = f2bf(acc[ai][bj][m][n][j] * rs); }
+                    __builtin_amdgcn_sched_barrier(0); }
+        }
+    }
+};
 struct EpiQKVB {
-    unsigned char* ws;
+    unsigned char* ws; const float* ssq;
     __device__ __forceinline__ void operator()(const Acc& acc, const Unit& u, int wr, int wc, int fr, int fq) const {
-        const int pn = u.pn; const unsigned rl = wr * 64 + fr, cw = wc * 32 + 8 * fq; const size_t rowt = (size_t)u.pm * 256;
+        const int pn = u.pn; unsigned rl = wr * 64 + fr, cw = wc * 32 + 8 * fq; OPAQUE(rl); OPAQUE(cw); const size_t rowt = (size_t)u.pm * 256;
+        float rs[2][4]; { float rv[2]; load_row_rs(rv, (const unsigned char*)(ssq + rowt * 16), wr, fr, fq);
+#pragma unroll
+            for (int ai = 0; ai < 2; ++ai)
+#pragma unroll
+                for (int m = 0; m < 4; ++m) rs[ai][m] = __shfl(rv[ai], m * 16 + fr); }
         if (pn < 12) {
             unsigned char* base = ws + OFF_QB + (rowt * 3072 + pn * 256) * 2; unsigned lo = (rl * 3072 + cw) * 2; OPAQUE(lo);
 #pragma unroll
@@ -231,84 +286,82 @@
 #pragma unroll
                 for (int m = 0; m < 4; ++m)
 #pragma unroll
-                    for (int bj = 0; bj < 2; ++bj) *(u32x4*)(base + (lo + (unsigned)(((ai * 128 + m * 16) * 3072 + bj * 128) * 2))) = pack8(acc[ai][bj][m][0], acc[ai][bj][m][1]);
+                    for (int bj = 0; bj < 2; ++bj) *(u32x4*)(base + (lo + (unsigned)(((ai * 128 + m * 16) * 3072 + bj * 128) * 2))) = pack8(acc[ai][bj][m][0] * rs[ai][m], acc[ai][bj][m][1] * rs[ai][m]);
         } else {
-            const int idx = pn - 12, gi = idx >> 1, isV = idx & 1, dsh = 2 * gi, lsh = 11 - dsh, b = u.pm >> 3, sb = ((u.pm & 7) * 256) >> dsh;
+            const int idx = pn - 12, gi = idx >> 1, dsh = 2 * gi, lsh = 11 - dsh, b = u.pm >> 3, sb = ((u.pm & 7) * 256) >> dsh;
             unsigned posl = ((rl & ((1u << dsh) - 1u)) << lsh) + (rl >> dsh) + sb; OPAQUE(posl);
             unsigned char* base = ws + OFF_KVB + (size_t)idx * 32 * MiB + ((size_t)b * 4 * 2048 * 64) * 2;
-            if (isV) {
-                unsigned lo = ((cw >> 6) * 2048 * 64 + (((cw & 63) >> 5) * 128 + (cw & 31)) * 8) * 2; OPAQUE(lo);
-#pragma unroll
-                for (int ai = 0; ai < 2; ++ai)
-#pragma unroll
-                    for (int m = 0; m < 4; ++m) { const unsigned p = posl + (unsigned)((ai * 128 + m * 16) >> dsh), kk = p & 31u, k16 = kk & 15u;
-                        const unsigned po = (((p >> 5) * 4 + (kk >> 4)) * 64 + ((k16 >> 2) & 1u) * 32) * 16 + (((k16 >> 3) << 2) + (k16 & 3u)) * 2;
-#pragma unroll
-                        for (int bj = 0; bj < 2; ++bj) { const f32x4 v0 = acc[ai][bj][m][0], v1 = acc[ai][bj][m][1];
-#pragma unroll
-                            for (int e = 0; e < 4; ++e) { *(bf16_t*)(base + (lo + po + (unsigned)(bj * 2 * 2048 * 64 * 2 + e * 16))) = f2bf(v0[e]);
-                                *(bf16_t*)(base + (lo + po + (unsigned)(bj * 2 * 2048 * 64 * 2 + (e + 4) * 16))) = f2bf(v1[e]); } } }
-            } else {
-                unsigned lo = ((cw >> 6) * 2048 * 64 + (((cw & 63) >> 4) * 64 + ((cw >> 3) & 1) * 32) * 8) * 2; OPAQUE(lo);
-#pragma unroll
-                for (int ai = 0; ai < 2; ++ai)
-#pragma unroll
-                    for (int m = 0; m < 4; ++m) { const unsigned p = posl + (unsigned)((ai * 128 + m * 16) >> dsh), po = ((p >> 5) * 256 + (p & 31u)) * 16;
-#pragma unroll
-                        for (int bj = 0; bj < 2; ++bj) *(u32x4*)(base + (lo + po + (unsigned)(bj * 2 * 2048 * 64 * 2))) = pack8(acc[ai][bj][m][0], acc[ai][bj][m][1]); }
-            }
+            unsigned lo = ((cw >> 6) * 2048 * 64 + (((cw & 63) >> 4) * 64 + ((cw >> 3) & 1) * 32) * 8) * 2; OPAQUE(lo);
+#pragma unroll
+            for (int ai = 0; ai < 2; ++ai)
+#pragma unroll
+                for (int m = 0; m < 4; ++m) { const unsigned p = posl + (unsigned)((ai * 128 + m * 16) >> dsh), po = ((p >> 5) * 256 + (p & 31u)) * 16;
+#pragma unroll
+                    for (int bj = 0; bj < 2; ++bj) *(u32x4*)(base + (lo + po + (unsigned)(bj * 2 * 2048 * 64 * 2))) = pack8(acc[ai][bj][m][0] * rs[ai][m], acc[ai][bj][m][1] * rs[ai][m]); }
         }
     }
 };
+template <bool NORM_OUT>
 struct EpiResid {
-    const float* xin; float* xout;
+    const float* xin; float* xout; unsigned char* hout; float* ssq;
     __device__ __forceinline__ void operator()(const Acc& acc, const Unit& u, int wr, int wc, int fr, int fq) const {
-        const unsigned rl = wr * 64 + fr, cw = wc * 32 + 8 * fq; const size_t t0 = ((size_t)u.pm * 256 * 1024 + u.pn * 256) * 4;
-        const unsigned char* bi = (const unsigned char*)xin + t0; unsigned char* bo = (unsigned char*)xout + t0; unsigned lo = (rl * 1024 + cw) * 4; OPAQUE(lo);
-#pragma unroll
-        for (int ai = 0; ai < 2; ++ai)
+        unsigned rl = wr * 64 + fr, cw = wc * 32 + 8 * fq; OPAQUE(rl); OPAQUE(cw); const size_t t0 = ((size_t)u.pm * 256 * 1024 + u.pn * 256) * 4;
+        const unsigned char* bi = (const unsigned char*)xin + t0; unsigned char* bo = (unsigned char*)xout + t0; unsigned char* bh = hout + (t0 >> 1); unsigned lo = (rl * 1024 + cw) * 4; OPAQUE(lo);
+        float* sq = ssq + ((size_t)u.pm * 256 + rl) * 16 + u.pn * 4 + wc;
+#pragma unroll
+        for (int ai = 0; ai < 2; ++ai) {
+            f32x4 xa[4][2][2];
 #pragma unroll
             for (int m = 0; m < 4; ++m)
 #pragma unroll
+                for (int bj = 0; bj < 2; ++bj) { const unsigned o = lo + (unsigned)(((ai * 128 + m * 16) * 1024 + bj * 128) * 4); xa[m][bj][0] = *(const f32x4*)(bi + o); xa[m][bj][1] = *(const f32x4*)(bi + o + 16); }
+            __builtin_amdgcn_sched_barrier(0);
+#pragma unroll
+            for (int m = 0; m < 4; ++m) { float q = 0.f;
+#pragma unroll
                 for (int bj = 0; bj < 2; ++bj) { const unsigned o = lo + (unsigned)(((ai * 128 + m * 16) * 1024 + bj * 128) * 4);
-                    const f32x4 a = *(const f32x4*)(bi + o), c = *(const f32x4*)(bi + o + 16);
-                    *(f32x4*)(bo + o) = a + acc[ai][bj][m][0]; *(f32x4*)(bo + o + 16) = c + acc[ai][bj][m][1]; }
+                    const f32x4 a = xa[m][bj][0] + acc[ai][bj][m][0], c = xa[m][bj][1] + acc[ai][bj][m][1];
+                    *(f32x4*)(bo + o) = a; *(f32x4*)(bo + o + 16) = c;
+                    if (NORM_OUT) { *(u32x4*)(bh + (o >> 1)) = pack8(a, c); q += (a[0] * a[0] + a[1] * a[1]) + (a[2] * a[2] + a[3] * a[3]) + (c[0] * c[0] + c[1] * c[1]) + (c[2] * c[2] + c[3] * c[3]); } }
+                if (NORM_OUT) { q += __shfl_xor(q, 16); q += __shfl_xor(q, 32); if (fq == 0) sq[(ai * 128 + m * 16) * 16] = q; } }
+        }
     }
 };
 struct EpiSwiglu {
-    unsigned char* act;
+    unsigned char* act; const float* ssq;
     __device__ __forceinline__ void operator()(const Acc& acc, const Unit& u, int wr, int wc, int fr, int fq) const {
-        const unsigned rl = wr * 64 + fr, cw = wc * 32 + 8 * fq; unsigned char* base = act + ((size_t)u.pm * 256 * FFH + u.pn * 128) * 2; unsigned lo = (rl * FFH + cw) * 2; OPAQUE(lo);
+        unsigned rl = wr * 64 + fr, cw = wc * 32 + 8 * fq; OPAQUE(rl); OPAQUE(cw); unsigned char* base = act + ((size_t)u.pm * 256 * FFH + u.pn * 128) * 2; unsigned lo = (rl * FFH + cw) * 2; OPAQUE(lo);
+        float rsv[2][4]; { float rv[2]; load_row_rs(rv, (const unsigned char*)(ssq + (size_t)u.pm * 256 * 16), wr, fr, fq);
 #pragma unroll
         for (int ai = 0; ai < 2; ++ai)
 #pragma unroll
-            for (int m = 0; m < 4; ++m) { f32x4 h0, h1;
-#pragma unroll
-                for (int e = 0; e < 4; ++e) { const float a0 = acc[ai][0][m][0][e], a1 = acc[ai][0][m][1][e];
-                    h0[e] = a0 * sigmoidf_(a0) * acc[ai][1][m][0][e]; h1[e] = a1 * sigmoidf_(a1) * acc[ai][1][m][1][e]; }
+            for (int m = 0; m < 4; ++m) rsv[ai][m] = __shfl(rv[ai], m * 16 + fr); }
+#pragma unroll
+        for (int ai = 0; ai < 2; ++ai)
+#pragma unroll
+            for (int m = 0; m < 4; ++m) { f32x4 h0, h1; const float rs = rsv[ai][m];
+#pragma unroll
+                for (int e = 0; e < 4; ++e) { const float a0 = acc[ai][0][m][0][e] * rs, a1 = acc[ai][0][m][1][e] * rs;
+                    h0[e] = a0 * sigmoidf_(a0) * (acc[ai][1][m][0][e] * rs); h1[e] = a1 * sigmoidf_(a1) * (acc[ai][1][m][1][e] * rs); }
                 *(u32x4*)(base + (lo + (unsigned)((ai * 128 + m * 16) * FFH * 2))) = pack8(h0, h1); }
     }
 };
 struct EpiCmp1 {
     unsigned char* ws;
     __device__ __forceinline__ void operator()(const Acc& acc, const Unit& u, int wr, int wc, int fr, int fq) const {
-        const int kv = u.pn; const unsigned rl = wr * 64 + fr, cw = wc * 32 + 8 * fq;
+        const int kv = u.pn; unsigned rl = wr * 64 + fr, cw = wc * 32 + 8 * fq; OPAQUE(rl); OPAQUE(cw);
         unsigned char* base = ws + OFF_G1 + (((size_t)kv * 16384 + (size_t)u.pm * 256) * 256) * 2; unsigned lo = (rl * 256 + cw) * 2; OPAQUE(lo);
-        const unsigned char* bp = ws + OFF_BIASP + (size_t)kv * 8 * 256 * 4; unsigned blo = cw * 4; OPAQUE(blo);
+        const unsigned char* bp = ws + OFF_BIAS1 + (size_t)kv * 256 * 4; unsigned blo = cw * 4; OPAQUE(blo);
 #pragma unroll
         for (int bj = 0; bj < 2; ++bj) {
-            float bias[8];
-#pragma unroll
-            for (int e = 0; e < 8; ++e) { float sb = 0.f;
-#pragma unroll
-                for (int q = 0; q < 8; ++q) sb += *(const float*)(bp + (blo + (unsigned)((q * 256 + bj * 128 + e) * 4))); bias[e] = sb; }
+            const f32x4 b0 = *(const f32x4*)(bp + (blo + (unsigned)(bj * 128 * 4))), b1 = *(const f32x4*)(bp + (blo + (unsigned)(bj * 128 * 4 + 16)));
 #pragma unroll
             for (int ai = 0; ai < 2; ++ai)
 #pragma unroll
                 for (int m = 0; m < 4; ++m) { f32x4 h0, h1;
 #pragma unroll
                     for (int e = 0; e < 4; ++e) {
-                        const float x0 = acc[ai][bj][m][0][e] + bias[e], x1 = acc[ai][bj][m][1][e] + bias[4 + e];
+                        const float x0 = acc[ai][bj][m][0][e] + b0[e], x1 = acc[ai][bj][m][1][e] + b1[e];
                         const float u0 = 0.7978845608028654f * (x0 + 0.044715f * x0 * x0 * x0), u1 = 0.7978845608028654f * (x1 + 0.044715f * x1 * x1 * x1);
                         h0[e] = x0 * sigmoidf_(2.f * u0); h1[e] = x1 * sigmoidf_(2.f * u1); }
                     *(u32x4*)(base + (lo + (unsigned)(((ai * 128 + m * 16) * 256 + bj * 128) * 2))) = pack8(h0, h1); }
@@ -334,18 +387,20 @@
         LDS_WAIT();
     }
 }
-__device__ __forceinline__ void norm_rows(const float* x, bf16_t* h, int gw, int NGW, int lane) {
+__device__ __forceinline__ void cast_rows(const float* x, bf16_t* h, float* ssq, int gw, int NGW, int lane) {
     for (int row = gw; row < T_TOK; row += NGW) {
         const f32x4* xr = (const f32x4*)(x + (size_t)row * DM) + lane; f32x4 v[4]; float s = 0.f;
 #pragma unroll
         for (int j = 0; j < 4; ++j) { v[j] = xr[64 * j]; s += (v[j][0] * v[j][0] + v[j][1] * v[j][1]) + (v[j][2] * v[j][2] + v[j][3] * v[j][3]); }
-        const float r = 1.f / sqrtf(wave_sum(s) * (1.f / DM) + 1e-6f);
+        s = wave_sum(s);
         u32x2* o = (u32x2*)(h + (size_t)row * DM) + lane;
 #pragma unroll
-        for (int j = 0; j < 4; ++j) { u32x2 w; w.x = cvt_pk_bf16(v[j][0] * r, v[j][1] * r); w.y = cvt_pk_bf16(v[j][2] * r, v[j][3] * r); o[64 * j] = w; }
-    }
-}
-__device__ __forceinline__ void final_norm_rows(float* x, const float* gain, int gw, int NGW, int lane) {
+        for (int j = 0; j < 4; ++j) { u32x2 w; w.x = cvt_pk_bf16(v[j][0], v[j][1]); w.y = cvt_pk_bf16(v[j][2], v[j][3]); o[64 * j] = w; }
+        if (lane < 16) ssq[(size_t)row * 16 + lane] = lane == 0 ? s : 0.f;
+    }
+}
+__device__ __forceinline__ void final_norm_rows(float* x, const float* gain, int gw, int NGW) {
+    const int lane = threadIdx.x & 63;
     f32x4 gv[4];
 #pragma unroll
     for (int j = 0; j < 4; ++j) gv[j] = ((const f32x4*)gain)[lane + 64 * j];
@@ -407,7 +462,8 @@
 
 constexpr int ATT_TAB = 1024  , ATT_HS_A = 2056  , ATT_HS_B = 136  , ATT_NEG = LDS_NEG;
 
-__device__ __forceinline__ void phaseA_attn(unsigned char* ws, LAS unsigned char* lds, int gw, int NGW, int lane) {
+__device__ __forceinline__ void phaseA_attn(unsigned char* ws, LAS unsigned char* lds, int gw, int NGW) {
+    const int lane = threadIdx.x & 63;
     const int r = lane & 31, h = lane >> 5, tk = r >> 2, rr = r & 3;
     const LAS unsigned char* lut = lds + LDS_LUT; const LAS float* bias2 = (const LAS float*)(lds + LDS_BIAS);
     { LAS float* tab = (LAS float*)(lds + ATT_TAB);
@@ -518,7 +574,8 @@
     }
 }
 
-__device__ __forceinline__ void phaseB_attn(unsigned char* ws, LAS unsigned char* lds, int gw, int NGW, int lane) {
+__device__ __forceinline__ void phaseB_attn(unsigned char* ws, LAS unsigned char* lds, int gw, int NGW) {
+    const int lane = threadIdx.x & 63;
     const int r = lane & 31, h = lane >> 5, tk = r >> 2, rr = r & 3;
     const LAS unsigned char* lut = lds + LDS_LUT; const LAS float* bias2 = (const LAS float*)(lds + LDS_BIAS);
     { LAS float* tab = (LAS float*)(lds + ATT_TAB);
@@ -552,7 +609,8 @@
     }
 }
 
-__device__ __forceinline__ void phase_cmp2(unsigned char* ws, int gw, int NGW, int lane) {
+__device__ __forceinline__ void phase_cmp2(unsigned char* ws, int gw, int NGW) {
+    const int lane = threadIdx.x & 63;
     const int r = lane & 31, h = lane >> 5;
     for (int item = gw; item < 1024; item += NGW) {
         const int kv = item >> 9, rt = item & 511;
@@ -597,43 +655,49 @@
         conv_weight(p.in[17] + (size_t)1024 * 5632, 1024, 5632, nf + 1024, (bf16_t*)(ws + OFF_WUP1), 0, 1, scr, gw, NGW, lane);
         conv_weight(p.in[18], 2816, 1024, nullptr, (bf16_t*)(ws + OFF_WDN0), 0, 0, scr, gw, NGW, lane);
         conv_weight(p.in[18] + (size_t)2816 * 1024, 2816, 1024, nullptr, (bf16_t*)(ws + OFF_WDN1), 0, 0, scr, gw, NGW, lane);
-        for (int item = gw; item < 64; item += NGW) { const int kv = item >> 5, ksl = (item >> 2) & 7, c = (item & 3) * 64 + lane;
+        for (int item = gw; item < 512; item += NGW) { const int kv = item >> 8, ksl = (item >> 2) & 63, c = (item & 3) * 64 + lane;
             const float* pe = kv ? p.in[9] : p.in[6]; const float* w1 = kv ? p.in[10] : p.in[7]; float a = 0.f;
 #pragma unroll 8
-            for (int kk = ksl * 256; kk < ksl * 256 + 256; ++kk) a += pe[kk] * w1[(size_t)kk * 256 + c];
-            ((float*)(ws + OFF_BIASP))[(kv * 8 + ksl) * 256 + c] = a; }
-        norm_rows(x_in, (bf16_t*)(ws + OFF_H), gw, NGW, lane);
+            for (int kk = ksl * 32; kk < ksl * 32 + 32; ++kk) a += pe[kk] * w1[(size_t)kk * 256 + c];
+            ((float*)(ws + OFF_BIASP))[(kv * 64 + ksl) * 256 + c] = a; }
+        cast_rows(x_in, (bf16_t*)(ws + OFF_H), (float*)(ws + OFF_SSQ), gw, NGW, lane);
     }
     grid.sync();
     pg8::StaticOrder S;
-    { pg8::Gemm g{(const char*)ws + OFF_H, (const char*)ws + OFF_WIN, 1024, 1024, 0, 0}; S.init(256, 11, gridDim.x, blockIdx.x); EpiWin E{ws, p.in[5]}; pg8::gemm_phase(lds, g, S, E); }
-    grid.sync();
-    { pg8::Gemm g{(const char*)ws + OFF_BRA, (const char*)ws + OFF_W1, 2048, 0, 1, 32 * MiB}; S.init(64, 2, gridDim.x, blockIdx.x); EpiCmp1 E{ws}; pg8::gemm_phase(lds, g, S, E); }
-    grid.sync();
-    phase_cmp2(ws, gw, NGW, lane);
-    grid.sync();
-    phaseA_attn(ws, lds, gw, NGW, lane);
-    grid.sync();
-    { pg8::Gemm g{(const char*)ws + OFF_O, (const char*)ws + OFF_WOUTA, 1024, 1024, 0, 0}; S.init(256, 4, gridDim.x, blockIdx.x); EpiResid E{x_in, X}; pg8::gemm_phase(lds, g, S, E); }
-    grid.sync();
-#define FFN_BLOCK(WUP, WDN) \
-    norm_rows(X, (bf16_t*)(ws + OFF_H), gw, NGW, lane); \
-    grid.sync(); \
-    { pg8::Gemm g{(const char*)ws + OFF_H, (const char*)ws + (WUP), 1024, 1024, 0, 0}; S.init(256, 22, gridDim.x, blockIdx.x); EpiSwiglu E{ws + OFF_ACT}; pg8::gemm_phase(lds, g, S, E); } \
-    grid.sync(); \
-    { pg8::Gemm g{(const char*)ws + OFF_ACT, (const char*)ws + (WDN), 2816, 2816, 0, 0}; S.init(256, 4, gridDim.x, blockIdx.x); EpiResid E{X, X}; pg8::gemm_phase(lds, g, S, E); } \
-    grid.sync();
-    FFN_BLOCK(OFF_WUP0, OFF_WDN0)
-    norm_rows(X, (bf16_t*)(ws + OFF_H), gw, NGW, lane);
-    grid.sync();
-    { pg8::Gemm g{(const char*)ws + OFF_H, (const char*)ws + OFF_WQKVB, 1024, 1024, 0, 0}; S.init(256, 18, gridDim.x, blockIdx.x); EpiQKVB E{ws}; pg8::gemm_phase(lds, g, S, E); }
-    grid.sync();
-    phaseB_attn(ws, lds, gw, NGW, lane);
-    grid.sync();
-    { pg8::Gemm g{(const char*)ws + OFF_O, (const char*)ws + OFF_WOUTB, 1024, 1024, 0, 0}; S.init(256, 4, gridDim.x, blockIdx.x); EpiResid E{X, X}; pg8::gemm_phase(lds, g, S, E); }
-    grid.sync();
-    FFN_BLOCK(OFF_WUP1, OFF_WDN1)
-    final_norm_rows(X, p.in[19], gw, NGW, lane);
+    float* const SSQ = (float*)(ws + OFF_SSQ);
+    { pg8::Gemm g{(const char*)ws + OFF_H, (const char*)ws + OFF_WIN, 1024, 1024, 0, 0};
+      { S.init(256, 9, gridDim.x, blockIdx.x, 1); EpiWin E{ws, p.in[5], SSQ}; pg8::gemm_phase<false>(lds, g, S, E); }
+      { S.init(256, 2, gridDim.x, blockIdx.x, 2); EpiV<0> E{ws, SSQ}; pg8::gemm_phase<true>(lds, g, S, E); }
+      if (gw < 8) { const int o = gw * 64 + lane; const float* pp = (const float*)(ws + OFF_BIASP) + (o >> 8) * 64 * 256 + (o & 255); float a = 0.f;
+#pragma unroll 8
+          for (int q = 0; q < 64; ++q) a += pp[q * 256];
+          ((float*)(ws + OFF_BIAS1))[o] = a; } }
+    grid.sync();
+    { pg8::Gemm g{(const char*)ws + OFF_BRA, (const char*)ws + OFF_W1, 2048, 0, 1, 32 * MiB}; S.init(64, 2, gridDim.x, blockIdx.x); EpiCmp1 E{ws}; pg8::gemm_phase<false>(lds, g, S, E); }
+    grid.sync();
+    phase_cmp2(ws, gw, NGW);
+    grid.sync();
+    phaseA_attn(ws, lds, gw, NGW);
+    grid.sync();
+    { pg8::Gemm g{(const char*)ws + OFF_O, (const char*)ws + OFF_WOUTA, 1024, 1024, 0, 0}; S.init(256, 4, gridDim.x, blockIdx.x); EpiResid<true> E{x_in, X, ws + OFF_H, SSQ + 16 * T_TOK}; pg8::gemm_phase<false>(lds, g, S, E); }
+    grid.sync();
+    { pg8::Gemm g{(const char*)ws + OFF_H, (const char*)ws + OFF_WUP0, 1024, 1024, 0, 0}; S.init(256, 22, gridDim.x, blockIdx.x); EpiSwiglu E{ws + OFF_ACT, SSQ + 16 * T_TOK}; pg8::gemm_phase<false>(lds, g, S, E); }
+    grid.sync();
+    { pg8::Gemm g{(const char*)ws + OFF_ACT, (const char*)ws + OFF_WDN0, 2816, 2816, 0, 0}; S.init(256, 4, gridDim.x, blockIdx.x); EpiResid<true> E{X, X, ws + OFF_H, SSQ + 32 * T_TOK}; pg8::gemm_phase<false>(lds, g, S, E); }
+    grid.sync();
+    { pg8::Gemm g{(const char*)ws + OFF_H, (const char*)ws + OFF_WQKVB, 1024, 1024, 0, 0};
+      { S.init(256, 15, gridDim.x, blockIdx.x, 3); EpiQKVB E{ws, SSQ + 32 * T_TOK}; pg8::gemm_phase<false>(lds, g, S, E); }
+      { S.init(256, 3, gridDim.x, blockIdx.x, 4); EpiV<1> E{ws, SSQ + 32 * T_TOK}; pg8::gemm_phase<true>(lds, g, S, E); } }
+    grid.sync();
+    phaseB_attn(ws, lds, gw, NGW);
+    grid.sync();
+    { pg8::Gemm g{(const char*)ws + OFF_O, (const char*)ws + OFF_WOUTB, 1024, 1024, 0, 0}; S.init(256, 4, gridDim.x, blockIdx.x); EpiResid<true> E{X, X, ws + OFF_H, SSQ + 48 * T_TOK}; pg8::gemm_phase<false>(lds, g, S, E); }
+    grid.sync();
+    { pg8::Gemm g{(const char*)ws + OFF_H, (const char*)ws + OFF_WUP1, 1024, 1024, 0, 0}; S.init(256, 22, gridDim.x, blockIdx.x); EpiSwiglu E{ws + OFF_ACT, SSQ + 48 * T_TOK}; pg8::gemm_phase<false>(lds, g, S, E); }
+    grid.sync();
+    { pg8::Gemm g{(const char*)ws + OFF_ACT, (const char*)ws + OFF_WDN1, 2816, 2816, 0, 0}; S.init(256, 4, gridDim.x, blockIdx.x); EpiResid<false> E{X, X, ws + OFF_H, SSQ}; pg8::gemm_phase<false>(lds, g, S, E); }
+    grid.sync();
+    final_norm_rows(X, p.in[19], gw, NGW);
 }
 
 extern "C" void kernel_launch(void* const* d_in, const int* in_sizes, int n_in, void* d_out, int out_size, void* d_ws, size_t ws_size, hipStream_t stream) {
```

Result: faster. 5.858 ms (-2.2%).
